# Kernel optimization log

Measured on AMD Instinct MI355X. Metric: run time of the kernel, lower is better.

## Reference

```python
"""Hybrid decoder trunk: DEPTH layers, each = [pre-RMSNorm -> one combined input projection ->
parallel causal token mixers (mLSTM matrix memory | multi-scale causal pooling | differential
attention with QK-norm + rotary) -> per-branch projection to D_MODEL -> per-channel sigmoid-gated
sum -> one output projection -> residual] then [pre-RMSNorm -> SwiGLU FFN -> residual].

Input  x: (BATCH, SEQ, D_MODEL) float32.
Output   : (BATCH, SEQ, D_MODEL) residual stream after DEPTH layers.
"""
import math
import jax, jax.numpy as jnp
from jax import lax
import numpy as np

D_MODEL = 1024
BATCH = 8
SEQ = 4096
DEPTH = 2

M_HEADS = 4
M_DH = D_MODEL // M_HEADS
M_W = M_HEADS * M_DH
M_CHUNK = 128
CONV_W = 4
POOL_WINDOWS = (2, 4, 8, 16)
POOL_GROUPS = 4
POOL_W = D_MODEL
POOL_G = POOL_W // POOL_GROUPS
A_HEADS = 8
A_DK = 64
A_DV = 2 * A_DK
A_QK_W = A_HEADS * 2 * A_DK
A_V_W = A_HEADS * A_DV
Q_BLOCK = 128
ROPE_THETA = 10000.0
N_BRANCH = 3
FF = -(-8 * D_MODEL // (3 * 256)) * 256
NORM_EPS = 1e-6
NEG_BIG = -1e30

SPLIT_SIZES = (M_W, M_W, M_W, M_W, M_HEADS, M_HEADS, POOL_W, A_QK_W, A_QK_W, A_V_W, N_BRANCH * D_MODEL)
N_IN = sum(SPLIT_SIZES)


def rmsnorm(x, g):
    xf = x.astype(jnp.float32)
    y = xf * lax.rsqrt(jnp.mean(xf * xf, axis=-1, keepdims=True) + NORM_EPS)
    return (y * g.astype(jnp.float32)).astype(x.dtype)


def rope(x):
    S, d = x.shape[-2], x.shape[-1]
    half = d // 2
    inv = ROPE_THETA ** (-jnp.arange(half, dtype=jnp.float32) / half)
    ang = jnp.arange(S, dtype=jnp.float32)[:, None] * inv[None, :]
    cos, sin = jnp.cos(ang), jnp.sin(ang)
    xf = x.astype(jnp.float32)
    x1, x2 = xf[..., :half], xf[..., half:]
    return jnp.concatenate([x1 * cos - x2 * sin, x2 * cos + x1 * sin], axis=-1).astype(x.dtype)


def causal_conv(u, w):
    C = u.shape[-1]
    return lax.conv_general_dilated(u, w[:, None, :].astype(u.dtype), window_strides=(1,),
                                    padding=((CONV_W - 1, 0),),
                                    dimension_numbers=('NWC', 'WIO', 'NWC'),
                                    feature_group_count=C)


def mlstm_chunkwise(q, k, v, i_pre, f_pre):
    """Stabilised mLSTM in chunkwise-parallel form.
    q,k,v: (B,H,S,Dh) f32; i_pre,f_pre: (B,H,S) f32. Returns (C_t q_t)/max(|n_t.q_t|,1) as (B,H,S,Dh)."""
    B, H, S, Dh = q.shape
    L = M_CHUNK
    NC = S // L
    q = q.reshape(B, H, NC, L, Dh) * (Dh ** -0.5)
    k = k.reshape(B, H, NC, L, Dh)
    v = v.reshape(B, H, NC, L, Dh)
    li = i_pre.reshape(B, H, NC, L)
    lf = jax.nn.log_sigmoid(f_pre).reshape(B, H, NC, L)
    b = jnp.cumsum(lf, axis=-1)
    g = b[..., -1]
    w_state = g[..., None] - b + li
    m_loc = jnp.max(w_state, axis=-1)
    e_state = jnp.exp(w_state - m_loc[..., None])
    C_loc = jnp.einsum('bhcsk,bhcsv->bhckv', k * e_state[..., None], v)
    n_loc = jnp.einsum('bhcs,bhcsk->bhck', e_state, k)

    def step(carry, inp):
        C, n, m = carry
        g_c, m_c, C_c, n_c = inp
        m_new = jnp.maximum(g_c + m, m_c)
        a = jnp.exp(g_c + m - m_new)
        bb = jnp.exp(m_c - m_new)
        C_new = a[..., None, None] * C + bb[..., None, None] * C_c
        n_new = a[..., None] * n + bb[..., None] * n_c
        return (C_new, n_new, m_new), (C, n, m)

    init = (jnp.zeros((B, H, Dh, Dh), jnp.float32), jnp.zeros((B, H, Dh), jnp.float32),
            jnp.full((B, H), NEG_BIG, jnp.float32))
    xs = (jnp.moveaxis(g, 2, 0), jnp.moveaxis(m_loc, 2, 0), jnp.moveaxis(C_loc, 2, 0), jnp.moveaxis(n_loc, 2, 0))
    _, (C_prev, n_prev, m_prev) = lax.scan(step, init, xs)
    C_prev = jnp.moveaxis(C_prev, 0, 2)
    n_prev = jnp.moveaxis(n_prev, 0, 2)
    m_prev = jnp.moveaxis(m_prev, 0, 2)

    causal = jnp.tril(jnp.ones((L, L), dtype=bool))
    Dm = jnp.where(causal, b[..., :, None] - b[..., None, :] + li[..., None, :], -jnp.inf)
    m_inter = b + m_prev[..., None]
    m_t = jnp.maximum(m_inter, jnp.max(Dm, axis=-1))
    P = jnp.exp(Dm - m_t[..., None])
    Sqk = jnp.einsum('bhcjd,bhcsd->bhcjs', q, k) * P
    inter = jnp.exp(m_inter - m_t)
    num = jnp.einsum('bhcjs,bhcsv->bhcjv', Sqk, v) + inter[..., None] * jnp.einsum('bhcjk,bhckv->bhcjv', q, C_prev)
    den = jnp.sum(Sqk, axis=-1) + inter * jnp.einsum('bhcjk,bhck->bhcj', q, n_prev)
    h = num / jnp.maximum(jnp.abs(den), jnp.exp(-m_t))[..., None]
    return h.reshape(B, H, S, Dh)


def pool_mixer(u, w_pool, scale):
    B, S, _ = u.shape
    uf = u.astype(jnp.float32)
    cs = jnp.concatenate([jnp.zeros((B, 1, POOL_W), jnp.float32), jnp.cumsum(uf, axis=1)], axis=1)
    pos1 = jnp.arange(1, S + 1)
    means = []
    for gi, w in enumerate(POOL_WINDOWS):
        c = cs[..., gi * POOL_G:(gi + 1) * POOL_G]
        lo = jnp.concatenate([jnp.zeros((B, w - 1, POOL_G), jnp.float32), c[:, :S - w + 1]], axis=1)
        cnt = jnp.minimum(pos1, w).astype(jnp.float32)
        means.append((c[:, 1:] - lo) / cnt[None, :, None])
    pooled = jnp.concatenate(means, axis=-1) - uf
    y = jnp.einsum('bsgi,gio->bsgo', pooled.reshape(B, S, POOL_GROUPS, POOL_G),
                   w_pool.astype(jnp.float32)).reshape(B, S, POOL_W)
    return (y * scale.astype(jnp.float32)).astype(u.dtype)


def diff_attention(q, k, v, lam):
    B, H, _, S, dk = q.shape
    nb = S // Q_BLOCK
    qb = jnp.moveaxis(q.reshape(B, H, 2, nb, Q_BLOCK, dk), 3, 0)
    kpos = jnp.arange(S)
    scale = dk ** -0.5

    def block(args):
        q_blk, blk = args
        s = jnp.einsum('bhcqd,bhckd->bhcqk', q_blk, k).astype(jnp.float32) * scale
        qpos = blk * Q_BLOCK + jnp.arange(Q_BLOCK)
        s = jnp.where(kpos[None, :] <= qpos[:, None], s, -jnp.inf)
        p = jax.nn.softmax(s, axis=-1)
        a = p[:, :, 0] - lam * p[:, :, 1]
        return jnp.einsum('bhqk,bhkd->bhqd', a, v.astype(jnp.float32))

    out = lax.map(block, (qb, jnp.arange(nb)))
    return jnp.moveaxis(out, 0, 2).reshape(B, H, S, v.shape[-1]).astype(v.dtype)


def hybrid_mixer(x, layer_idx, g_mix, w_in, b_if, conv_qk, w_m_out, w_pool, pool_scale,
                 g_qk, lam_p, g_diff_head, w_diff_out, w_out):
    B, S, _ = x.shape
    h = rmsnorm(x, g_mix)
    proj = h @ w_in
    mq, mk, mv, mo, mi, mf, pu, aq, ak, av, gate_pre = jnp.split(
        proj, np.cumsum(SPLIT_SIZES)[:-1].tolist(), axis=-1)

    qk = jax.nn.silu(causal_conv(jnp.concatenate([mq, mk], axis=-1), conv_qk))
    mq, mk = jnp.split(qk, 2, axis=-1)

    def heads(t):
        return t.reshape(B, S, M_HEADS, M_DH).transpose(0, 2, 1, 3).astype(jnp.float32)

    i_pre = (mi + b_if[:M_HEADS]).astype(jnp.float32).transpose(0, 2, 1)
    f_pre = (mf + b_if[M_HEADS:]).astype(jnp.float32).transpose(0, 2, 1)
    hm = mlstm_chunkwise(heads(mq), heads(mk), heads(mv), i_pre, f_pre)
    hm = hm.transpose(0, 2, 1, 3).reshape(B, S, M_W).astype(x.dtype)
    y_m = (jax.nn.sigmoid(mo) * hm) @ w_m_out

    y_p = pool_mixer(pu, w_pool, pool_scale)

    q = aq.reshape(B, S, A_HEADS, 2, A_DK).transpose(0, 2, 3, 1, 4)
    k = ak.reshape(B, S, A_HEADS, 2, A_DK).transpose(0, 2, 3, 1, 4)
    q = rope(rmsnorm(q, g_qk[0]))
    k = rope(rmsnorm(k, g_qk[1]))
    v = av.reshape(B, S, A_HEADS, A_DV).transpose(0, 2, 1, 3)
    lam_init = 0.8 - 0.6 * math.exp(-0.3 * layer_idx)
    lp = lam_p.astype(jnp.float32)
    lam = jnp.exp(jnp.sum(lp[0] * lp[1])) - jnp.exp(jnp.sum(lp[2] * lp[3])) + lam_init
    o = diff_attention(q, k, v, lam)
    o = rmsnorm(o, g_diff_head) * (1.0 - lam_init)
    y_a = o.transpose(0, 2, 1, 3).reshape(B, S, A_V_W) @ w_diff_out

    g_m, g_p, g_a = jnp.split(jax.nn.sigmoid(gate_pre), N_BRANCH, axis=-1)
    merged = g_m * y_m + g_p * y_p + g_a * y_a
    return merged @ w_out


def swiglu_ffn(x, g_ffn, w_gate_up, w_down):
    h = rmsnorm(x, g_ffn)
    gate, up = jnp.split(h @ w_gate_up, 2, axis=-1)
    return (jax.nn.silu(gate) * up) @ w_down


def setup_inputs(seed: int = 0) -> dict:
    key = jax.random.key(seed)
    ks = jax.random.split(key, 18)
    f32 = jnp.float32

    def nrm(k, shape, scale):
        return jax.random.normal(k, shape, f32) * scale

    x = nrm(ks[0], (BATCH, SEQ, D_MODEL), 1.0)
    g_mix = 1.0 + nrm(ks[1], (DEPTH, D_MODEL), 0.02)
    w_in = nrm(ks[2], (DEPTH, D_MODEL, N_IN), D_MODEL ** -0.5)
    b_i = nrm(ks[3], (DEPTH, M_HEADS), 0.1)
    b_f = jnp.linspace(3.0, 6.0, M_HEADS, dtype=f32)[None, :] + nrm(ks[4], (DEPTH, M_HEADS), 0.1)
    b_if = jnp.concatenate([b_i, b_f], axis=-1)
    conv_qk = nrm(ks[5], (DEPTH, CONV_W, 2 * M_W), CONV_W ** -0.5)
    w_m_out = nrm(ks[6], (DEPTH, M_W, D_MODEL), M_W ** -0.5)
    w_pool = nrm(ks[7], (DEPTH, POOL_GROUPS, POOL_G, POOL_G), POOL_G ** -0.5)
    pool_scale = 1.0 + nrm(ks[8], (DEPTH, POOL_W), 0.02)
    g_qk = 1.0 + nrm(ks[9], (DEPTH, 2, A_DK), 0.02)
    lam_p = nrm(ks[10], (DEPTH, 4, A_DK), 0.1)
    g_diff_head = 1.0 + nrm(ks[11], (DEPTH, A_DV), 0.02)
    w_diff_out = nrm(ks[12], (DEPTH, A_V_W, D_MODEL), A_V_W ** -0.5)
    w_out = nrm(ks[13], (DEPTH, D_MODEL, D_MODEL), D_MODEL ** -0.5)
    g_ffn = 1.0 + nrm(ks[14], (DEPTH, D_MODEL), 0.02)
    w_gate_up = nrm(ks[15], (DEPTH, D_MODEL, 2 * FF), D_MODEL ** -0.5)
    w_down = nrm(ks[16], (DEPTH, FF, D_MODEL), FF ** -0.5)
    return {"x": x, "g_mix": g_mix, "w_in": w_in, "b_if": b_if, "conv_qk": conv_qk,
            "w_m_out": w_m_out, "w_pool": w_pool, "pool_scale": pool_scale, "g_qk": g_qk,
            "lam_p": lam_p, "g_diff_head": g_diff_head, "w_diff_out": w_diff_out, "w_out": w_out,
            "g_ffn": g_ffn, "w_gate_up": w_gate_up, "w_down": w_down}


def reference(x, g_mix, w_in, b_if, conv_qk, w_m_out, w_pool, pool_scale, g_qk, lam_p,
              g_diff_head, w_diff_out, w_out, g_ffn, w_gate_up, w_down):
    for l in range(DEPTH):
        x = x + hybrid_mixer(x, l, g_mix[l], w_in[l], b_if[l], conv_qk[l], w_m_out[l], w_pool[l],
                             pool_scale[l], g_qk[l], lam_p[l], g_diff_head[l], w_diff_out[l], w_out[l])
        x = x + swiglu_ffn(x, g_ffn[l], w_gate_up[l], w_down[l])
    return x
```

## Files before the change

kernel.hip:

```cpp
#include <hip/hip_runtime.h>
#include <hip/hip_cooperative_groups.h>
#include <cstdio>
#include <cstdint>
namespace cg = cooperative_groups;
namespace pg8 {
#define PG8_LAS __attribute__((address_space(3)))
typedef unsigned short bf16_t;
typedef short bf16x8 __attribute__((ext_vector_type(8)));
typedef float f32x4 __attribute__((ext_vector_type(4)));
typedef unsigned u32x4 __attribute__((ext_vector_type(4)));
constexpr int BM = 256, BK = 64, HALF = 128, HTB = HALF * BK * 2  , STAGE_BYTES = 8 * HTB, NXCD = 8, WGM = 8;

__host__ __device__ __forceinline__ int lds_byte(int r, int c) { const int st = (r >> 4) * 2 + (c >> 5), rr = r & 15, cc = c & 31, ob = rr * 64 + cc * 2; return st * 1024 + (ob ^ (((ob >> 9) & 1) << 5)); }
__host__ __device__ __forceinline__ void stage_rc(int b, int& R, int& C) { const int st = b / 1024, sb = b % 1024, swz = sb ^ (((sb >> 9) & 1) << 5); R = (st >> 1) * 16 + swz / 64; C = (st & 1) * 32 + (swz % 64) / 2; }
__host__ __device__ __forceinline__ int perm32(int rho) { const int n = rho >> 4, i = rho & 15; return 8 * (i >> 2) + 4 * n + (i & 3); }

struct Unit { int pm, pn; };
struct Gemm { const bf16_t* A; const bf16_t* Bt; int M, N, K, lda, a_pn_off; };

struct StaticOrder {
    int nM, nN, nwg, G, c;
    __host__ __device__ void init(int M, int N, int G_, int c_) { nM = M / BM; nN = N / BM; nwg = nM * nN; G = G_; c = c_; }
    __host__ __device__ bool next(int i, Unit& u) const {
        const long L = (long)i * G + c; if (L >= nwg) return false;
        int wgid = (int)L; { const int q = nwg / NXCD, r = nwg % NXCD, xcd = wgid % NXCD, off = wgid / NXCD; wgid = (xcd < r ? xcd * (q + 1) : r * (q + 1) + (xcd - r) * q) + off; }
        const int nig = WGM * nN, gid = wgid / nig, fm = gid * WGM, gsz = (nM - fm) < WGM ? (nM - fm) : WGM;
        u.pm = fm + ((wgid % nig) % gsz); u.pn = (wgid % nig) / gsz; return true;
    }
    __device__ __forceinline__ void a_ready(const Unit&) const {}
    __device__ __forceinline__ void done(const Unit&) const {}
};

typedef float f32x2_t __attribute__((ext_vector_type(2))); typedef __bf16 bf16x2_t __attribute__((ext_vector_type(2)));
__device__ __forceinline__ unsigned cvt_pk_bf16(float lo, float hi) { const f32x2_t v = {lo, hi}; const bf16x2_t b = __builtin_convertvector(v, bf16x2_t); return __builtin_bit_cast(unsigned, b); }
__device__ __forceinline__ float fsigmoid(float x) { return __builtin_amdgcn_rcpf(1.0f + __expf(-x)); }
__device__ __forceinline__ float bflo(unsigned u) { return __uint_as_float(u << 16); }
__device__ __forceinline__ float bfhi(unsigned u) { return __uint_as_float(u & 0xffff0000u); }

struct EpiProj {
    static constexpr bool PERM = true, AFTER_DRAIN = false;
    bf16_t* O; int ldc;
    __device__ __forceinline__ void operator()(const f32x4 (&acc)[2][2][4][2], const Unit& u, int wr, int wc, int fr, int fq) const {
        const bool sg = (u.pn >= 12 && u.pn < 16) || (u.pn >= 32);
        const int row0 = u.pm * BM + wr * 64 + fr, col0 = u.pn * BM + wc * 32 + 8 * fq;
#pragma unroll
        for (int ai = 0; ai < 2; ++ai)
#pragma unroll
            for (int m = 0; m < 4; ++m) { bf16_t* rowp = O + (size_t)(row0 + ai * HALF + m * 16) * ldc + col0;
#pragma unroll
                for (int bj = 0; bj < 2; ++bj) { f32x4 v0 = acc[ai][bj][m][0], v1 = acc[ai][bj][m][1];
                    if (sg) {
#pragma unroll
                        for (int i = 0; i < 4; ++i) { v0[i] = fsigmoid(v0[i]); v1[i] = fsigmoid(v1[i]); } }
                    u32x4 w; w.x = cvt_pk_bf16(v0[0], v0[1]); w.y = cvt_pk_bf16(v0[2], v0[3]); w.z = cvt_pk_bf16(v1[0], v1[1]); w.w = cvt_pk_bf16(v1[2], v1[3]);
                    *(u32x4*)(rowp + bj * HALF) = w; } }
    }
};
struct EpiMerge {
    static constexpr bool PERM = true, AFTER_DRAIN = false;
    bf16_t* O; const bf16_t* Gt; int ld; int first;
    __device__ __forceinline__ void operator()(const f32x4 (&acc)[2][2][4][2], const Unit& u, int wr, int wc, int fr, int fq) const {
        const int row0 = u.pm * BM + wr * 64 + fr, col0 = u.pn * BM + wc * 32 + 8 * fq;
#pragma unroll
        for (int ai = 0; ai < 2; ++ai) {
            u32x4 gv[4][2], pv[4][2];
#pragma unroll
            for (int m = 0; m < 4; ++m)
#pragma unroll
                for (int bj = 0; bj < 2; ++bj) { const size_t ro = (size_t)(row0 + ai * HALF + m * 16) * ld + col0 + bj * HALF;
                    gv[m][bj] = *(const u32x4*)(Gt + ro); pv[m][bj] = first ? (u32x4){0u, 0u, 0u, 0u} : *(const u32x4*)(O + ro); }
#pragma unroll
            for (int m = 0; m < 4; ++m)
#pragma unroll
                for (int bj = 0; bj < 2; ++bj) { const size_t ro = (size_t)(row0 + ai * HALF + m * 16) * ld + col0 + bj * HALF;
                    const f32x4 v0 = acc[ai][bj][m][0], v1 = acc[ai][bj][m][1]; const u32x4 g4 = gv[m][bj], p4 = pv[m][bj];
                    float o[8];
                    o[0] = v0[0] * bflo(g4.x) + bflo(p4.x); o[1] = v0[1] * bfhi(g4.x) + bfhi(p4.x); o[2] = v0[2] * bflo(g4.y) + bflo(p4.y); o[3] = v0[3] * bfhi(g4.y) + bfhi(p4.y);
                    o[4] = v1[0] * bflo(g4.z) + bflo(p4.z); o[5] = v1[1] * bfhi(g4.z) + bfhi(p4.z); o[6] = v1[2] * bflo(g4.w) + bflo(p4.w); o[7] = v1[3] * bfhi(g4.w) + bfhi(p4.w);
                    u32x4 w; w.x = cvt_pk_bf16(o[0], o[1]); w.y = cvt_pk_bf16(o[2], o[3]); w.z = cvt_pk_bf16(o[4], o[5]); w.w = cvt_pk_bf16(o[6], o[7]);
                    *(u32x4*)(O + ro) = w; }
        }
    }
};
struct EpiResid {
    static constexpr bool PERM = false, AFTER_DRAIN = false;
    const float* base; float* out; int ldc;
    __device__ __forceinline__ void operator()(const f32x4 (&acc)[2][2][4][2], const Unit& u, int wr, int wc, int fr, int fq) const {
        const int row0 = u.pm * BM + wr * 64 + fr, col0 = u.pn * BM + wc * 32 + 4 * fq;
#pragma unroll
        for (int ai = 0; ai < 2; ++ai) {
            f32x4 b[4][2][2];
#pragma unroll
            for (int m = 0; m < 4; ++m) { const size_t off = (size_t)(row0 + ai * HALF + m * 16) * ldc + col0;
#pragma unroll
                for (int bj = 0; bj < 2; ++bj)
#pragma unroll
                    for (int n = 0; n < 2; ++n) b[m][bj][n] = *(const f32x4*)(base + off + bj * HALF + n * 16); }
#pragma unroll
            for (int m = 0; m < 4; ++m) { const size_t off = (size_t)(row0 + ai * HALF + m * 16) * ldc + col0;
#pragma unroll
                for (int bj = 0; bj < 2; ++bj)
#pragma unroll
                    for (int n = 0; n < 2; ++n) *(f32x4*)(out + off + bj * HALF + n * 16) = b[m][bj][n] + acc[ai][bj][m][n]; }
        }
    }
};
struct EpiSwiGLU {
    static constexpr bool PERM = true, AFTER_DRAIN = false;
    bf16_t* O; int ldc;
    __device__ __forceinline__ void operator()(const f32x4 (&acc)[2][2][4][2], const Unit& u, int wr, int wc, int fr, int fq) const {
        const int row0 = u.pm * BM + wr * 64 + fr, col0 = u.pn * HALF + wc * 32 + 8 * fq;
#pragma unroll
        for (int ai = 0; ai < 2; ++ai)
#pragma unroll
            for (int m = 0; m < 4; ++m) { bf16_t* rowp = O + (size_t)(row0 + ai * HALF + m * 16) * ldc + col0;
                float o[8];
#pragma unroll
                for (int n = 0; n < 2; ++n)
#pragma unroll
                    for (int i = 0; i < 4; ++i) { const float gt = acc[ai][0][m][n][i], up = acc[ai][1][m][n][i]; o[n * 4 + i] = gt * fsigmoid(gt) * up; }
                u32x4 w; w.x = cvt_pk_bf16(o[0], o[1]); w.y = cvt_pk_bf16(o[2], o[3]); w.z = cvt_pk_bf16(o[4], o[5]); w.w = cvt_pk_bf16(o[6], o[7]);
                *(u32x4*)rowp = w; }
    }
};
template <class Epi, class Sched, bool ALIGN_EPI = false, bool SP2 = false>
__device__ __forceinline__ void gemm_phase(PG8_LAS unsigned char* lds, const Gemm g, const Sched& S, const Epi& E) {
    int tid_ = threadIdx.x; asm volatile("" : "+v"(tid_)); const int tid = tid_, wid = __builtin_amdgcn_readfirstlane(tid >> 6), lane = tid & 63, wr = wid >> 2, wc = wid & 3, fr = lane & 15, fq = lane >> 4;
    const int K = g.K, nt = K / BK;
    unsigned voffA[2], voffB[2];
#pragma unroll
    for (int i = 0; i < 2; ++i) { int R, C; stage_rc(tid * 16 + i * 8192, R, C); const int Rb = Epi::PERM ? ((R & ~31) + perm32(R & 31)) : R;
        voffA[i] = (unsigned)(R * g.lda + C) * 2u; voffB[i] = (unsigned)(Rb * K + C) * 2u; }
    const size_t kstep = (size_t)(BK * 2);
    const size_t hstepA = (size_t)HALF * g.lda * 2, hstepB = (size_t)HALF * K * 2;
    const size_t tstepA = 2 * hstepA, tstepB = 2 * hstepB, pnoffA = (size_t)g.a_pn_off * 2;
    const unsigned ldsw = (unsigned)wid * 1024u;
    const int aoff = lds_byte(wr * 64 + fr, fq * 8), boff = lds_byte(wc * 32 + fr, fq * 8);
#define PG8_SA(b, h) (((b) * 2 + (h)) * HTB)
#define PG8_SB(b, h) ((4 + (b) * 2 + (h)) * HTB)
#define PG8_STAGE(bufoff, gbase, voff) do { _Pragma("unroll") for (int _i = 0; _i < 2; ++_i) \
        __builtin_amdgcn_global_load_lds((const unsigned*)((const char*)(gbase) + (voff)[_i]), (PG8_LAS unsigned*)(lds + (bufoff) + ldsw + _i * 8192), 16, 0, 0); } while (0)
#define PG8_LDA(dst, b, h) do { _Pragma("unroll") for (int m = 0; m < 4; ++m) _Pragma("unroll") for (int k = 0; k < 2; ++k) dst[m][k] = *(const PG8_LAS bf16x8*)(lds + PG8_SA(b, h) + aoff + m * 2048 + k * 1024); } while (0)
#define PG8_LDB(dst, b, h) do { _Pragma("unroll") for (int n = 0; n < 2; ++n) _Pragma("unroll") for (int k = 0; k < 2; ++k) dst[n][k] = *(const PG8_LAS bf16x8*)(lds + PG8_SB(b, h) + boff + n * 2048 + k * 1024); } while (0)
#define PG8_MMA(ai, bj, At, Bt) do { __builtin_amdgcn_s_setprio(1); _Pragma("unroll") for (int m = 0; m < 4; ++m) _Pragma("unroll") for (int n = 0; n < 2; ++n) _Pragma("unroll") for (int k = 0; k < 2; ++k) \
        acc[ai][bj][m][n] = __builtin_amdgcn_mfma_f32_16x16x32_bf16(Bt[n][k], At[m][k], acc[ai][bj][m][n], 0, 0, 0); __builtin_amdgcn_s_setprio(0); } while (0)
#define PG8_WAIT_V(n) asm volatile("s_waitcnt vmcnt(" #n ")" ::: "memory")
#define PG8_WAIT_L(n) asm volatile("s_waitcnt lgkmcnt(" #n ")" ::: "memory")
#define PG8_BAR __builtin_amdgcn_s_barrier()
#define PG8_SCHED __builtin_amdgcn_sched_barrier(0)
    Unit cur, nxt; int ui = 0;
    if (!S.next(0, cur)) return;
    f32x4 acc[2][2][4][2];
#pragma unroll
    for (int a = 0; a < 2; ++a)
#pragma unroll
        for (int b = 0; b < 2; ++b)
#pragma unroll
            for (int m = 0; m < 4; ++m)
#pragma unroll
                for (int n = 0; n < 2; ++n) acc[a][b][m][n] = (f32x4){0.f, 0.f, 0.f, 0.f};
    bf16x8 At[4][2], B0[2][2], B1[2][2];
    const char* cA = (const char*)g.A + (size_t)cur.pm * tstepA + (size_t)cur.pn * pnoffA; const char* cB = (const char*)g.Bt + (size_t)cur.pn * tstepB;
    S.a_ready(cur);
    if constexpr (SP2) {
        PG8_STAGE(PG8_SB(0, 0), cB, voffB); PG8_STAGE(PG8_SB(0, 1), cB + hstepB, voffB); PG8_STAGE(PG8_SA(0, 0), cA, voffA); PG8_STAGE(PG8_SA(0, 1), cA + hstepA, voffA);
        if (wr == 1) PG8_BAR;
        PG8_WAIT_V(2); PG8_BAR;
        PG8_STAGE(PG8_SB(1, 0), cB + kstep, voffB); PG8_STAGE(PG8_SA(1, 0), cA + kstep, voffA); PG8_STAGE(PG8_SB(1, 1), cB + hstepB + kstep, voffB);
        PG8_WAIT_V(6); PG8_BAR;
    } else {
        PG8_STAGE(PG8_SB(0, 0), cB, voffB); PG8_STAGE(PG8_SA(0, 0), cA, voffA); PG8_STAGE(PG8_SB(0, 1), cB + hstepB, voffB); PG8_STAGE(PG8_SA(0, 1), cA + hstepA, voffA);
        if (wr == 1) PG8_BAR;
        PG8_WAIT_V(4); PG8_BAR;
        PG8_STAGE(PG8_SB(1, 0), cB + kstep, voffB); PG8_STAGE(PG8_SA(1, 0), cA + kstep, voffA); PG8_STAGE(PG8_SB(1, 1), cB + hstepB + kstep, voffB);
        PG8_WAIT_V(6); PG8_BAR;
    }
    for (;;) {
        const bool has_next = S.next(ui + 1, nxt);
        const char* nA = has_next ? (const char*)g.A + (size_t)nxt.pm * tstepA + (size_t)nxt.pn * pnoffA : cA; const char* nB = has_next ? (const char*)g.Bt + (size_t)nxt.pn * tstepB : cB;
        for (int t = 0; t < nt; t += 2) {
            const bool last = (t == nt - 2);
            const char* a1 = cA + (size_t)(t + 1) * kstep;
            const char* a2 = last ? nA : cA + (size_t)(t + 2) * kstep; const char* b2 = last ? nB : cB + (size_t)(t + 2) * kstep;
            const char* a3 = a2 + kstep; const char* b3 = b2 + kstep;
            if (last && has_next) S.a_ready(nxt);
            if constexpr (SP2) {
            PG8_LDB(B0, 0, 0); PG8_LDB(B1, 0, 1); PG8_SCHED; PG8_LDA(At, 0, 0); PG8_STAGE(PG8_SA(1, 1), a1 + hstepA, voffA);
            PG8_WAIT_V(8); PG8_WAIT_L(0); PG8_BAR; PG8_MMA(0, 0, At, B0); PG8_MMA(0, 1, At, B1); PG8_BAR; PG8_SCHED;
            PG8_LDA(At, 0, 1); PG8_STAGE(PG8_SB(0, 0), b2, voffB); PG8_STAGE(PG8_SB(0, 1), b2 + hstepB, voffB); PG8_STAGE(PG8_SA(0, 0), a2, voffA);
            PG8_WAIT_V(8); PG8_WAIT_L(0); PG8_BAR; PG8_MMA(1, 0, At, B0); PG8_MMA(1, 1, At, B1); PG8_BAR; PG8_SCHED;
            PG8_LDB(B0, 1, 0); PG8_LDB(B1, 1, 1); PG8_SCHED; PG8_LDA(At, 1, 0); PG8_STAGE(PG8_SA(0, 1), a2 + hstepA, voffA);
            PG8_WAIT_V(8); PG8_WAIT_L(0); PG8_BAR; PG8_MMA(0, 0, At, B0); PG8_MMA(0, 1, At, B1); PG8_BAR; PG8_SCHED;
            PG8_LDA(At, 1, 1); PG8_STAGE(PG8_SB(1, 0), b3, voffB); PG8_STAGE(PG8_SB(1, 1), b3 + hstepB, voffB); PG8_STAGE(PG8_SA(1, 0), a3, voffA);
            PG8_WAIT_V(8); PG8_WAIT_L(0); PG8_BAR; PG8_MMA(1, 0, At, B0); PG8_MMA(1, 1, At, B1); PG8_BAR; PG8_SCHED;
            } else {
            PG8_LDB(B0, 0, 0); PG8_SCHED; PG8_LDA(At, 0, 0); PG8_STAGE(PG8_SA(1, 1), a1 + hstepA, voffA);
            PG8_WAIT_L(8); PG8_BAR; PG8_WAIT_L(0); PG8_MMA(0, 0, At, B0); PG8_BAR; PG8_SCHED;
            PG8_LDB(B1, 0, 1); PG8_STAGE(PG8_SB(0, 0), b2, voffB);
            PG8_BAR; PG8_WAIT_L(0); PG8_MMA(0, 1, At, B1); PG8_BAR;
            PG8_LDA(At, 0, 1); PG8_STAGE(PG8_SA(0, 0), a2, voffA);
            PG8_BAR; PG8_WAIT_L(0); PG8_MMA(1, 0, At, B0); PG8_BAR; PG8_SCHED;
            PG8_STAGE(PG8_SB(0, 1), b2 + hstepB, voffB);
            PG8_WAIT_V(6); PG8_BAR; PG8_MMA(1, 1, At, B1); PG8_BAR;
            PG8_LDB(B0, 1, 0); PG8_SCHED; PG8_LDA(At, 1, 0); PG8_STAGE(PG8_SA(0, 1), a2 + hstepA, voffA);
            PG8_WAIT_L(8); PG8_BAR; PG8_WAIT_L(0); PG8_MMA(0, 0, At, B0); PG8_BAR; PG8_SCHED;
            PG8_LDB(B1, 1, 1); PG8_STAGE(PG8_SB(1, 0), b3, voffB);
            PG8_BAR; PG8_WAIT_L(0); PG8_MMA(0, 1, At, B1); PG8_BAR;
            PG8_LDA(At, 1, 1); PG8_STAGE(PG8_SA(1, 0), a3, voffA);
            PG8_BAR; PG8_WAIT_L(0); PG8_MMA(1, 0, At, B0); PG8_BAR; PG8_SCHED;
            PG8_STAGE(PG8_SB(1, 1), b3 + hstepB, voffB);
            PG8_WAIT_V(6); PG8_BAR; PG8_MMA(1, 1, At, B1); PG8_BAR;
            }
        }
        if constexpr (ALIGN_EPI) { if (wr == 0) PG8_BAR; }
        if constexpr (!Epi::AFTER_DRAIN) { E(acc, cur, wr, wc, fr, fq); S.done(cur); }
        if (!has_next) break;
#pragma unroll
        for (int a = 0; a < 2; ++a)
#pragma unroll
            for (int b = 0; b < 2; ++b)
#pragma unroll
                for (int m = 0; m < 4; ++m)
#pragma unroll
                    for (int n = 0; n < 2; ++n) acc[a][b][m][n] = (f32x4){0.f, 0.f, 0.f, 0.f};
        cur = nxt; cA = nA; cB = nB; ++ui;
        if constexpr (ALIGN_EPI) { if (wr == 1) PG8_BAR; }
    }
    PG8_WAIT_V(0);
    if constexpr (!ALIGN_EPI) { if (wr == 0) PG8_BAR; }
    PG8_BAR;
    if constexpr (Epi::AFTER_DRAIN) { E.fused(acc, cur, wr, wc, fr, fq, lds, wid, lane); S.done(cur); }
#undef PG8_SA
#undef PG8_SB
#undef PG8_STAGE
#undef PG8_LDA
#undef PG8_LDB
#undef PG8_MMA
#undef PG8_WAIT_V
#undef PG8_WAIT_L
#undef PG8_BAR
#undef PG8_SCHED
}
}

#define LAS __attribute__((address_space(3)))
typedef unsigned short bf16_t;
typedef short bf16x8 __attribute__((ext_vector_type(8)));
typedef short s16x4 __attribute__((ext_vector_type(4)));
typedef float f32x4 __attribute__((ext_vector_type(4)));
typedef unsigned u32x4 __attribute__((ext_vector_type(4)));
typedef unsigned u32x2 __attribute__((ext_vector_type(2)));
using pg8::cvt_pk_bf16; using pg8::bflo; using pg8::bfhi; using pg8::fsigmoid;

constexpr int DM = 1024, NBATCH = 8, SEQ = 4096, TT = NBATCH * SEQ, NIN = 11272, NP = 11264, FF = 2816;
constexpr int GB = 4, TG = GB * SEQ, NGRP = NBATCH / GB;
constexpr int NBH = GB * 4;
constexpr int LDS_BYTES = 147456;
constexpr int NTHR = 512;
constexpr int C_MQ = 0, C_MK = 1024, C_MV = 2048, C_MO = 3072, C_PU = 4096, C_AQ = 5120, C_AK = 6144, C_AV = 7168, C_GT = 8192;
constexpr size_t MiB = 1u << 20;
constexpr size_t WS_ROPE = 1 * MiB;
constexpr size_t WS_WIN = 2 * MiB, WS_WMO = 24 * MiB, WS_WPOOL = 26 * MiB, WS_WDIFF = 27 * MiB, WS_WOUT = 29 * MiB, WS_WGU = 31 * MiB, WS_WDN = 42 * MiB;
constexpr size_t WS_GIF = 48 * MiB;
constexpr size_t WS_MV = 48 * MiB + 512 * 1024;
constexpr size_t WS_NST = 49 * MiB;
constexpr size_t WS_HN = 50 * MiB;
constexpr size_t WS_CST = 82 * MiB;
constexpr size_t WS_PROJ = 146 * MiB;
constexpr size_t WS_END = 498 * MiB;

__device__ __forceinline__ int my_tid() { int t = threadIdx.x; asm volatile("" : "+v"(t)); return t; }
__device__ __forceinline__ float wave_sum(float v) {
#pragma unroll
    for (int o = 1; o < 64; o <<= 1) v += __shfl_xor(v, o);
    return v;
}
__device__ __forceinline__ float wave_max(float v) {
#pragma unroll
    for (int o = 1; o < 64; o <<= 1) v = fmaxf(v, __shfl_xor(v, o));
    return v;
}
typedef short v4i16_t __attribute__((ext_vector_type(4)));
__device__ __forceinline__ s16x4 vtr(const LAS char* p) { return __builtin_bit_cast(s16x4, __builtin_amdgcn_ds_read_tr16_b64_v4i16((LAS v4i16_t*)p)); }
__device__ __forceinline__ bf16x8 trfrag(const LAS char* base, int pitch, int k0, int n0, int lane) {
    const int g = lane >> 4, q = (lane & 15) >> 2, p = lane & 3;
    const LAS char* a = base + (k0 + 4 * g + q) * pitch + (n0 + 4 * p) * 2;
    const s16x4 lo = vtr(a), hi = vtr(a + 16 * pitch);
    return (bf16x8){lo[0], lo[1], lo[2], lo[3], hi[0], hi[1], hi[2], hi[3]};
}
__device__ __forceinline__ bf16x8 rowfrag(const LAS char* base, int pitch, int r0, int c0, int lane) {
    return *(const LAS bf16x8*)(base + (r0 + (lane & 15)) * pitch + (c0 + 8 * (lane >> 4)) * 2);
}
__device__ __forceinline__ bf16x8 rowfrag_perm(const LAS char* base, int pitch, int r0, int c0, int lane) {
    const LAS char* a = base + (r0 + (lane & 15)) * pitch + (c0 + 4 * (lane >> 4)) * 2;
    const s16x4 lo = *(const LAS s16x4*)a, hi = *(const LAS s16x4*)(a + 32);
    return (bf16x8){lo[0], lo[1], lo[2], lo[3], hi[0], hi[1], hi[2], hi[3]};
}
__device__ __forceinline__ f32x4 mfma16(bf16x8 a, bf16x8 b, f32x4 c) { return __builtin_amdgcn_mfma_f32_16x16x32_bf16(a, b, c, 0, 0, 0); }
__device__ __forceinline__ void unpack8(const u32x4 v, float (&f)[8]) {
    f[0] = bflo(v.x); f[1] = bfhi(v.x); f[2] = bflo(v.y); f[3] = bfhi(v.y); f[4] = bflo(v.z); f[5] = bfhi(v.z); f[6] = bflo(v.w); f[7] = bfhi(v.w);
}
__device__ __forceinline__ u32x4 pack8(const float (&f)[8]) {
    u32x4 w; w.x = cvt_pk_bf16(f[0], f[1]); w.y = cvt_pk_bf16(f[2], f[3]); w.z = cvt_pk_bf16(f[4], f[5]); w.w = cvt_pk_bf16(f[6], f[7]); return w;
}
#define LDS_WAIT() asm volatile("s_waitcnt lgkmcnt(0)" ::: "memory")
#define BAR_LDS() do { asm volatile("s_waitcnt lgkmcnt(0)" ::: "memory"); __builtin_amdgcn_s_barrier(); asm volatile("" ::: "memory"); } while (0)

struct Args { const float* in[16]; float* out; unsigned char* ws; int ph_lo, ph_hi; };
#define XB_TMO      128
#define XB_XCNT(j)  (256  + 64 * (j))
#define XB_XSUB(j)  (1280 + 64 * (j))
#define XB_XGEN(j)  (2304 + 64 * (j))
#define XB_TOP      3328
#define XB_TOPGEN   3392
#define XCD_BAR_WORDS 3456
#define XB_SPIN_CAP (1u << 18)

__device__ __forceinline__ unsigned xb_ld(unsigned* p)              { return __hip_atomic_load(p, __ATOMIC_RELAXED, __HIP_MEMORY_SCOPE_AGENT); }
__device__ __forceinline__ unsigned xb_add(unsigned* p, unsigned v) { return __hip_atomic_fetch_add(p, v, __ATOMIC_RELAXED, __HIP_MEMORY_SCOPE_AGENT); }
__device__ __forceinline__ unsigned xb_xcc_id() { return (unsigned)__builtin_amdgcn_s_getreg((3 << 11) | 20) & 0xFu; }
#define XB_SPIN(cond, bar) do { unsigned _sp = 0; while (cond) { __builtin_amdgcn_s_sleep(1); \
    if ((++_sp & 255u) == 0u) { if (xb_ld(&(bar)[XB_TMO])) break; if (_sp > XB_SPIN_CAP) { atomicAdd(&(bar)[XB_TMO], 1u); break; } } } } while (0)

struct XcdBarrier {
    unsigned* bar; unsigned x;
    volatile LAS unsigned* st;
};

__device__ __forceinline__ XcdBarrier xcd_barrier_post(unsigned* bar, volatile LAS unsigned* st) {
    XcdBarrier b; b.bar = bar; b.x = xb_xcc_id(); b.st = st;
    if (threadIdx.x == 0) (void)xb_add(&bar[XB_XCNT(b.x)], 1u);
    return b;
}
__device__ __forceinline__ void xcd_barrier_complete(unsigned* bar, unsigned x, unsigned& nloc, unsigned& nx) {
    const unsigned G = gridDim.x * gridDim.y * gridDim.z;
    unsigned sum, cnt, mine, sp = 0u;
    for (;;) {
        sum = 0u; cnt = 0u; mine = 0u;
#pragma unroll
        for (unsigned j = 0; j < 16; ++j) { const unsigned c = xb_ld(&bar[XB_XCNT(j)]); sum += c; cnt += (c > 0u) ? 1u : 0u; mine = (j == x) ? c : mine; }
        if (sum == G) break;
        __builtin_amdgcn_s_sleep(1);
        if ((++sp & 255u) == 0u) { if (xb_ld(&bar[XB_TMO])) break; if (sp > XB_SPIN_CAP) { atomicAdd(&bar[XB_TMO], 1u); break; } }
    }
    nloc = mine > 0u ? mine : 1u; nx = cnt > 0u ? cnt : 1u;
}

__device__ __forceinline__ void xcd_barrier(const XcdBarrier& b) {
    asm volatile("s_waitcnt vmcnt(0)" ::: "memory");
    __syncthreads();
    if (threadIdx.x == 0) {
        unsigned* bar = b.bar;
        __builtin_amdgcn_s_waitcnt(0);
        unsigned nloc = b.st[0], nx = b.st[1];
        if (nloc == 0u) { xcd_barrier_complete(bar, b.x, nloc, nx); b.st[0] = nloc; b.st[1] = nx; }
        const unsigned old = xb_add(&bar[XB_XSUB(b.x)], 1u);
        const unsigned gen = old / nloc;
        if (old + 1u == (gen + 1u) * nloc) {
            __builtin_amdgcn_fence(__ATOMIC_RELEASE, "agent");
            asm volatile("s_waitcnt vmcnt(0)" ::: "memory");
            const unsigned og = xb_add(&bar[XB_TOP], 1u);
            const unsigned tg = og / nx;
            if (og + 1u == (tg + 1u) * nx) xb_add(&bar[XB_TOPGEN], 1u);
            else XB_SPIN(xb_ld(&bar[XB_TOPGEN]) == tg, bar);
            __builtin_amdgcn_fence(__ATOMIC_ACQUIRE, "agent");
            xb_add(&bar[XB_XGEN(b.x)], 1u);
            asm volatile("s_waitcnt vmcnt(0)" ::: "memory");
        } else {
            XB_SPIN(xb_ld(&bar[XB_XGEN(b.x)]) == gen, bar);
            __builtin_amdgcn_fence(__ATOMIC_ACQUIRE, "agent");
            asm volatile("s_waitcnt vmcnt(0)" ::: "memory");
        }
    }
    __syncthreads();
}


__device__ __forceinline__ void cvt_item(const float* W, int ldw, int k0, int srccol0, bf16_t* WT, int K, int dstrow0, const float* rowscale, LAS float* scr, int lane) {
    float wv[32];
#pragma unroll
    for (int i = 0; i < 32; ++i) { const int kk = 2 * i + (lane >> 5); wv[i] = W[(size_t)(k0 + kk) * ldw + srccol0 + (lane & 31)]; }
#pragma unroll
    for (int i = 0; i < 32; ++i) { const int kk = 2 * i + (lane >> 5); scr[kk * 33 + (lane & 31)] = wv[i]; }
    LDS_WAIT();
    const int c = lane & 7;
#pragma unroll
    for (int j = 0; j < 4; ++j) { const int n = (lane >> 3) + 8 * j; const LAS float* s = scr + (8 * c) * 33 + n;
        const float sc = rowscale ? rowscale[n] : 1.0f;
        u32x4 o; o.x = cvt_pk_bf16(s[0 * 33] * sc, s[1 * 33] * sc); o.y = cvt_pk_bf16(s[2 * 33] * sc, s[3 * 33] * sc); o.z = cvt_pk_bf16(s[4 * 33] * sc, s[5 * 33] * sc); o.w = cvt_pk_bf16(s[6 * 33] * sc, s[7 * 33] * sc);
        *(u32x4*)(WT + (size_t)(dstrow0 + n) * K + k0 + 8 * c) = o; }
    LDS_WAIT();
}
__device__ __forceinline__ void phase_weights(const Args& a, int l, LAS unsigned char* lds) {
    const int tid = my_tid(), lane = tid & 63, wave = tid >> 6;
    LAS float* scr = (LAS float*)(lds + wave * 8704);
    const int gw = blockIdx.x * 8 + wave, NGW = gridDim.x * 8;
    unsigned char* ws = a.ws;
    const float* w_in = a.in[2] + (size_t)l * DM * NIN;
    const float* w_mo = a.in[5] + (size_t)l * DM * DM;
    const float* w_pool = a.in[6] + (size_t)l * 4 * 256 * 256;
    const float* pscale = a.in[7] + (size_t)l * DM;
    const float* w_diff = a.in[11] + (size_t)l * DM * DM;
    const float* w_out = a.in[12] + (size_t)l * DM * DM;
    const float* w_gu = a.in[14] + (size_t)l * DM * 2 * FF;
    const float* w_dn = a.in[15] + (size_t)l * FF * DM;
    constexpr int I0 = 16 * (NP / 32), I1 = 16 * 32, I2 = 4 * 4 * 8, I3 = I1, I4 = I1, I5 = 16 * (2 * FF / 32), I6 = (FF / 64) * 32;
    constexpr int NIT = I0 + I1 + I2 + I3 + I4 + I5 + I6;
    for (int it = gw; it < NIT; it += NGW) {
        int r = it;
        if (r < I0) { const int nb = r % (NP / 32), kb = r / (NP / 32), n0 = nb * 32; cvt_item(w_in, NIN, kb * 64, n0 < 4096 ? n0 : n0 + 8, (bf16_t*)(ws + WS_WIN), DM, n0, nullptr, scr, lane); continue; } r -= I0;
        if (r < I1) { const int nb = r % 32, kb = r / 32; cvt_item(w_mo, DM, kb * 64, nb * 32, (bf16_t*)(ws + WS_WMO), DM, nb * 32, nullptr, scr, lane); continue; } r -= I1;
        if (r < I2) { const int g = r / 32, q = r % 32, nb = q % 8, kb = q / 8; cvt_item(w_pool + g * 65536, 256, kb * 64, nb * 32, (bf16_t*)(ws + WS_WPOOL), 256, g * 256 + nb * 32, pscale + g * 256 + nb * 32, scr, lane); continue; } r -= I2;
        if (r < I3) { const int nb = r % 32, kb = r / 32; cvt_item(w_diff, DM, kb * 64, nb * 32, (bf16_t*)(ws + WS_WDIFF), DM, nb * 32, nullptr, scr, lane); continue; } r -= I3;
        if (r < I4) { const int nb = r % 32, kb = r / 32; cvt_item(w_out, DM, kb * 64, nb * 32, (bf16_t*)(ws + WS_WOUT), DM, nb * 32, nullptr, scr, lane); continue; } r -= I4;
        if (r < I5) { const int nb = r % (2 * FF / 32), kb = r / (2 * FF / 32), n0 = nb * 32, pn = n0 >> 8, wi = n0 & 255;
            const int sc0 = wi < 128 ? 128 * pn + wi : FF + 128 * pn + (wi - 128);
            cvt_item(w_gu, 2 * FF, kb * 64, sc0, (bf16_t*)(ws + WS_WGU), DM, n0, nullptr, scr, lane); continue; } r -= I5;
        { const int nb = r % 32, kb = r / 32; cvt_item(w_dn, DM, kb * 64, nb * 32, (bf16_t*)(ws + WS_WDN), FF, nb * 32, nullptr, scr, lane); }
    }
    if (l == 0) {
        float2* tab = (float2*)(ws + WS_ROPE);
        for (int e = blockIdx.x * NTHR + tid; e < SEQ * 32; e += gridDim.x * NTHR) {
            const int pos = e >> 5, i = e & 31;
            double inv = 1.0; const double rr = 0.74989420933245582730;
            for (int j = 0; j < i; ++j) inv *= rr;
            const double t2 = inv * inv; double cs = 1.0, sn = inv, tc = 1.0, tsn = inv;
#pragma unroll
            for (int n = 1; n <= 12; ++n) { tc *= -t2 / (double)((2 * n - 1) * (2 * n)); cs += tc; tsn *= -t2 / (double)((2 * n) * (2 * n + 1)); sn += tsn; }
            double zr = 1.0, zi = 0.0, br = cs, bi = sn;
            for (int b = 0; b < 12; ++b) { if ((pos >> b) & 1) { const double nr = zr * br - zi * bi, ni = zr * bi + zi * br; zr = nr; zi = ni; } const double sr = br * br - bi * bi, si = 2.0 * br * bi; br = sr; bi = si; }
            tab[e] = make_float2((float)zr, (float)zi);
        }
    }
}

template <bool GATES>
__device__ __forceinline__ void phase_norm(const float* x, const float* gain, bf16_t* hn, int nrows, const float* w_in_l, const float* bif, float* gif, LAS unsigned char* lds) {
    const int tid = my_tid(), lane = tid & 63, wave = tid >> 6;
    LAS float* wif = (LAS float*)lds;
    f32x4 wr[GATES ? 8 : 1][4];
    if (GATES) {
        float wt[16];
#pragma unroll
        for (int i = 0; i < 16; ++i) { const int idx = tid + NTHR * i, k = idx >> 3, e = idx & 7; wt[i] = w_in_l[(size_t)k * NIN + 4096 + e]; }
#pragma unroll
        for (int i = 0; i < 16; ++i) { const int idx = tid + NTHR * i, k = idx >> 3, e = idx & 7; wif[e * 1024 + k] = wt[i]; }
        __syncthreads();
#pragma unroll
        for (int e = 0; e < 8; ++e)
#pragma unroll
            for (int j = 0; j < 4; ++j) wr[e][j] = *(const LAS f32x4*)(wif + e * 1024 + 4 * lane + 256 * j);
    }
    const int gw = blockIdx.x * 8 + wave, NGW = gridDim.x * 8;
    f32x4 gv[4];
#pragma unroll
    for (int j = 0; j < 4; ++j) gv[j] = *(const f32x4*)(gain + 4 * lane + 256 * j);
    f32x4 v[4], nx[4];
    if (gw < nrows) { const f32x4* xr = (const f32x4*)(x + (size_t)gw * DM) + lane;
#pragma unroll
        for (int j = 0; j < 4; ++j) nx[j] = xr[64 * j]; }
    for (int row = gw; row < nrows; row += NGW) {
        float ss = 0.f;
#pragma unroll
        for (int j = 0; j < 4; ++j) v[j] = nx[j];
        if (row + NGW < nrows) { const f32x4* xr = (const f32x4*)(x + (size_t)(row + NGW) * DM) + lane;
#pragma unroll
            for (int j = 0; j < 4; ++j) nx[j] = xr[64 * j]; }
#pragma unroll
        for (int j = 0; j < 4; ++j) ss += (v[j].x * v[j].x + v[j].y * v[j].y) + (v[j].z * v[j].z + v[j].w * v[j].w);
        const float rstd = 1.0f / sqrtf(wave_sum(ss) * (1.0f / DM) + 1e-6f);
        u32x2* o8 = (u32x2*)(hn + (size_t)row * DM) + lane;
#pragma unroll
        for (int j = 0; j < 4; ++j) { v[j] = v[j] * rstd * gv[j]; u32x2 w; w.x = cvt_pk_bf16(v[j].x, v[j].y); w.y = cvt_pk_bf16(v[j].z, v[j].w); o8[64 * j] = w; }
        if (GATES) {
            float ga[8];
#pragma unroll
            for (int e = 0; e < 8; ++e) { float s = 0.f;
#pragma unroll
                for (int j = 0; j < 4; ++j) { const f32x4 w = wr[e][j]; s += (v[j].x * w.x + v[j].y * w.y) + (v[j].z * w.z + v[j].w * w.w); }
                ga[e] = s; }
            float h4[4], h2[2], h1;
            { const bool up = (lane & 32) != 0;
#pragma unroll
              for (int i = 0; i < 4; ++i) { const float mine = up ? ga[4 + i] : ga[i], other = up ? ga[i] : ga[4 + i]; h4[i] = mine + __shfl_xor(other, 32); } }
            { const bool up = (lane & 16) != 0;
#pragma unroll
              for (int i = 0; i < 2; ++i) { const float mine = up ? h4[2 + i] : h4[i], other = up ? h4[i] : h4[2 + i]; h2[i] = mine + __shfl_xor(other, 16); } }
            { const bool up = (lane & 8) != 0; const float mine = up ? h2[1] : h2[0], other = up ? h2[0] : h2[1]; h1 = mine + __shfl_xor(other, 8); }
            h1 += __shfl_xor(h1, 4); h1 += __shfl_xor(h1, 2); h1 += __shfl_xor(h1, 1);
            if ((lane & 7) == 0) {
                const int e = 4 * (lane >> 5) + 2 * ((lane >> 4) & 1) + ((lane >> 3) & 1);
                const float pre = h1 + bif[e];
                gif[(size_t)row * 8 + e] = (e < 4) ? pre : (fminf(pre, 0.f) - log1pf(__expf(-fabsf(pre))));
            }
        }
    }
    __syncthreads();
}

constexpr int PIT = 544;
constexpr int XOFF = 0, YOFF = 128 * PIT, VECOFF = 2 * 128 * PIT;
__device__ __forceinline__ void load_plain(LAS char* dst, const bf16_t* src, size_t gpitch, int tid) {
#pragma unroll
    for (int i = 0; i < 8; ++i) { const int id = tid + NTHR * i, row = id >> 5, cc = id & 31;
        const u32x4 v = *(const u32x4*)(src + (size_t)row * gpitch + cc * 8);
        *(LAS u32x4*)(dst + row * PIT + cc * 16) = v; }
}
__device__ __forceinline__ void load_plain_issue(u32x4 (&pre)[8], const bf16_t* src, size_t gpitch, int tid) {
#pragma unroll
    for (int i = 0; i < 8; ++i) { const int id = tid + NTHR * i, row = id >> 5, cc = id & 31; pre[i] = *(const u32x4*)(src + (size_t)row * gpitch + cc * 8); }
}
__device__ __forceinline__ void load_plain_commit(LAS char* dst, const u32x4 (&pre)[8], int tid) {
#pragma unroll
    for (int i = 0; i < 8; ++i) { const int id = tid + NTHR * i, row = id >> 5, cc = id & 31; *(LAS u32x4*)(dst + row * PIT + cc * 16) = pre[i]; }
}
__device__ __forceinline__ void load_conv_issue(u32x4 (&rw)[11], const bf16_t* src, int pos0, int tid) {
    const int cg = tid & 31, r0 = (tid >> 5) * 8;
#pragma unroll
    for (int j = 0; j < 11; ++j) { const int rr = r0 - 3 + j;
        if (j >= 3 || pos0 + rr >= 0) rw[j] = *(const u32x4*)(src + (ptrdiff_t)rr * NP + cg * 8); else rw[j] = (u32x4){0u, 0u, 0u, 0u}; }
}
__device__ __forceinline__ void load_conv_finish(LAS char* dst, const u32x4 (&rw)[11], const float* cw  , const LAS float* rowscale, float cscale, int tid) {
    const int cg = tid & 31, r0 = (tid >> 5) * 8;
    float w[4][8];
#pragma unroll
    for (int j = 0; j < 4; ++j) { const f32x4 a = *(const f32x4*)(cw + j * 2048 + cg * 8), b = *(const f32x4*)(cw + j * 2048 + cg * 8 + 4);
        w[j][0] = a.x; w[j][1] = a.y; w[j][2] = a.z; w[j][3] = a.w; w[j][4] = b.x; w[j][5] = b.y; w[j][6] = b.z; w[j][7] = b.w; }
    float sc8[8];
#pragma unroll
    for (int r = 0; r < 8; ++r) sc8[r] = rowscale ? rowscale[r0 + r] : cscale;
    float u[3][8];
#pragma unroll
    for (int j = 0; j < 3; ++j) unpack8(rw[j], u[j]);
#pragma unroll
    for (int r = 0; r < 8; ++r) {
        float x[8]; unpack8(rw[3 + r], x);
        const float sc = sc8[r];
        float o[8];
#pragma unroll
        for (int e = 0; e < 8; ++e) { const float cv = (w[0][e] * u[0][e] + w[1][e] * u[1][e]) + (w[2][e] * u[2][e] + w[3][e] * x[e]); o[e] = cv * fsigmoid(cv) * sc;
            u[0][e] = u[1][e]; u[1][e] = u[2][e]; u[2][e] = x[e]; }
        *(LAS u32x4*)(dst + (r0 + r) * PIT + cg * 16) = pack8(o);
    }
}
__device__ __forceinline__ void load_conv(LAS char* dst, const bf16_t* src, int pos0, const float* cw, const LAS float* rowscale, float cscale, int tid) {
    u32x4 rw[11]; load_conv_issue(rw, src, pos0, tid); load_conv_finish(dst, rw, cw, rowscale, cscale, tid);
}
__device__ __forceinline__ void load_gates(LAS float* vec, const float* gif, int t0, int h, int tid) {
    LAS float* li = vec; LAS float* bc = vec + 128; LAS float* tot = vec + 256;
    const int lane = tid & 63;
    float v = 0.f;
    if (tid < 128) { const float liv = gif[(size_t)(t0 + tid) * 8 + h]; v = gif[(size_t)(t0 + tid) * 8 + 4 + h]; li[tid] = liv;
#pragma unroll
        for (int o = 1; o < 64; o <<= 1) { const float uu = __shfl_up(v, o); if (lane >= o) v += uu; }
        if (tid == 63) tot[0] = v; }
    __syncthreads();
    if (tid < 128) { if (tid >= 64) v += tot[0]; bc[tid] = v; }
}

__device__ __forceinline__ void m1_item(LAS char* lds, const bf16_t* proj, const float* gif, bf16_t* Cst, float* nst, float* gch, float* mloc, const float* convw, int bhl, int c) {
    const int tid = my_tid(), lane = tid & 63, wid = __builtin_amdgcn_readfirstlane(tid >> 6), g = lane >> 4, fr = lane & 15;
    const int bl = bhl >> 2, h = bhl & 3, item = bhl * 32 + c, t0 = bl * SEQ + c * 128;
    LAS char* X = lds + XOFF; LAS char* Y = lds + YOFF; LAS float* vec = (LAS float*)(lds + VECOFF);
    LAS float* li = vec; LAS float* bc = vec + 128; LAS float* es = vec + 272;
    load_gates(vec, gif, t0, h, tid);
    __syncthreads();
    const float gtot = bc[127];
    const float w0 = gtot - bc[lane] + li[lane], w1 = gtot - bc[lane + 64] + li[lane + 64];
    const float ml = wave_max(fmaxf(w0, w1));
    if (tid < 128) es[tid] = __expf(gtot - bc[tid] + li[tid] - ml);
    if (tid == 0) { gch[item] = gtot; mloc[item] = ml; }
    __syncthreads();
    { u32x4 pv[8]; load_plain_issue(pv, proj + (size_t)t0 * NP + C_MV + h * 256, NP, tid);
      load_conv(X, proj + (size_t)t0 * NP + C_MK + h * 256, c * 128, convw + 1024 + h * 256, es, 1.0f, tid);
      load_plain_commit(Y, pv, tid); }
    __syncthreads();
    { float sn = 0.f; const LAS char* xc = X + ((tid >> 8) * 64) * PIT + (tid & 255) * 2;
#pragma unroll 16
        for (int r = 0; r < 64; ++r) sn += __uint_as_float((unsigned)(*(const LAS unsigned short*)(xc + r * PIT)) << 16);
        vec[400 + tid] = sn; }
    bf16_t* Co = Cst + (size_t)item * 65536;
#pragma unroll 1
    for (int hk = 0; hk < 2; ++hk) {
        f32x4 acc[2][8];
#pragma unroll
        for (int i = 0; i < 2; ++i)
#pragma unroll
            for (int j = 0; j < 8; ++j) acc[i][j] = (f32x4){0.f, 0.f, 0.f, 0.f};
        const LAS char* Xh = X + hk * 256;
#pragma unroll 1
        for (int t = 0; t < 4; ++t) {
            const bf16x8 v0 = trfrag(Y, PIT, 32 * t, 16 * (2 * wid), lane), v1 = trfrag(Y, PIT, 32 * t, 16 * (2 * wid + 1), lane);
            bf16x8 kf[8];
#pragma unroll
            for (int kb = 0; kb < 8; ++kb) kf[kb] = trfrag(Xh, PIT, 32 * t, 16 * kb, lane);
            __builtin_amdgcn_sched_barrier(0);
#pragma unroll
            for (int kb = 0; kb < 8; ++kb) { acc[0][kb] = mfma16(v0, kf[kb], acc[0][kb]); acc[1][kb] = mfma16(v1, kf[kb], acc[1][kb]); }
        }
#pragma unroll
        for (int i = 0; i < 2; ++i)
#pragma unroll
            for (int kb = 0; kb < 8; ++kb) { u32x2 w; w.x = cvt_pk_bf16(acc[i][kb][0], acc[i][kb][1]); w.y = cvt_pk_bf16(acc[i][kb][2], acc[i][kb][3]);
                *(u32x2*)(Co + (size_t)(128 * hk + 16 * kb + fr) * 256 + 16 * (2 * wid + i) + 4 * g) = w; }
    }
    __syncthreads();
    if (tid < 256) nst[(size_t)item * 256 + tid] = vec[400 + tid] + vec[656 + tid];
    __syncthreads();
}

__device__ __forceinline__ void phase_scan(bf16_t* Cst, float* nst, const float* gch, const float* mloc, float* mprev) {
    const int tid = my_tid();
    for (int i = blockIdx.x * NTHR + tid; i < NBH * 8192 + NBH * 256; i += gridDim.x * NTHR) {
        if (i < NBH * 8192) {
            const int bh = i >> 13, e8 = i & 8191;
            float st[8];
#pragma unroll
            for (int e = 0; e < 8; ++e) st[e] = 0.f;
            float m = -1e30f;
            for (int c0 = 0; c0 < 32; c0 += 8) {
                u32x4 ld[8];
#pragma unroll
                for (int j = 0; j < 8; ++j) ld[j] = *(const u32x4*)(Cst + ((size_t)(bh * 32 + c0 + j) * 65536 + e8 * 8));
#pragma unroll
                for (int j = 0; j < 8; ++j) { const int c = c0 + j; const float gc = gch[bh * 32 + c], mc = mloc[bh * 32 + c];
                    const float mn = fmaxf(gc + m, mc), aa = __expf(gc + m - mn), bb = __expf(mc - mn);
                    float lc[8]; unpack8(ld[j], lc);
                    *(u32x4*)(Cst + ((size_t)(bh * 32 + c) * 65536 + e8 * 8)) = pack8(st);
#pragma unroll
                    for (int e = 0; e < 8; ++e) st[e] = aa * st[e] + bb * lc[e];
                    if (e8 == 0) mprev[bh * 32 + c] = m;
                    m = mn; }
            }
        } else {
            const int j = i - NBH * 8192, bh = j >> 8, k = j & 255;
            float st = 0.f, m = -1e30f;
            for (int c = 0; c < 32; ++c) { const float gc = gch[bh * 32 + c], mc = mloc[bh * 32 + c];
                const float mn = fmaxf(gc + m, mc), aa = __expf(gc + m - mn), bb = __expf(mc - mn);
                const size_t o = (size_t)(bh * 32 + c) * 256 + k; const float lc = nst[o]; nst[o] = st; st = aa * st + bb * lc; m = mn; }
        }
    }
}

__device__ __forceinline__ void m3_item(LAS char* lds, bf16_t* proj, const float* gif, const bf16_t* Cst, const float* nst, const float* mprev, const float* convw, int bhl, int c) {
    const int tid = my_tid(), lane = tid & 63, wid = __builtin_amdgcn_readfirstlane(tid >> 6), g = lane >> 4, fr = lane & 15;
    const int bl = bhl >> 2, h = bhl & 3, item = bhl * 32 + c, t0 = bl * SEQ + c * 128;
    LAS char* X = lds + XOFF; LAS char* Y = lds + YOFF; LAS float* vec = (LAS float*)(lds + VECOFF);
    LAS float* li = vec; LAS float* bc = vec + 128; LAS float* npv = vec + 272;
    { u32x4 rq[11], rk[11];
      load_conv_issue(rq, proj + (size_t)t0 * NP + C_MQ + h * 256, c * 128, tid);
      load_conv_issue(rk, proj + (size_t)t0 * NP + C_MK + h * 256, c * 128, tid);
      const float npl = (tid < 256) ? nst[(size_t)item * 256 + tid] : 0.f;
      load_gates(vec, gif, t0, h, tid);
      if (tid < 256) npv[tid] = npl;
      load_conv_finish(X, rq, convw + h * 256, nullptr, 0.0625f, tid);
      load_conv_finish(Y, rk, convw + 1024 + h * 256, nullptr, 1.0f, tid); }
    __syncthreads();
    const int j0 = 16 * wid, jj = j0 + fr;
    bf16x8 pf[4]; float den, inter, mt;
    u32x4 pre[8];
    load_plain_issue(pre, Cst + (size_t)item * 65536, 256, tid);
    {
        f32x4 S[8];
#pragma unroll
        for (int sb = 0; sb < 8; ++sb) S[sb] = (f32x4){0.f, 0.f, 0.f, 0.f};
#pragma unroll 1
        for (int t = 0; t < 8; ++t) { const bf16x8 qb = rowfrag(X, PIT, j0, 32 * t, lane);
            bf16x8 kf[8];
#pragma unroll
            for (int sb = 0; sb < 8; ++sb) kf[sb] = rowfrag(Y, PIT, 16 * sb, 32 * t, lane);
            __builtin_amdgcn_sched_barrier(0);
#pragma unroll
            for (int sb = 0; sb < 8; ++sb) S[sb] = mfma16(kf[sb], qb, S[sb]); }
        float qn = 0.f;
        { const LAS char* qr = X + jj * PIT + (64 * g) * 2;
#pragma unroll 2
            for (int i = 0; i < 8; ++i) { const u32x4 v = *(const LAS u32x4*)(qr + 16 * i); float f[8]; unpack8(v, f);
                const f32x4 n0 = *(const LAS f32x4*)(npv + 64 * g + 8 * i), n1 = *(const LAS f32x4*)(npv + 64 * g + 8 * i + 4);
                qn += (f[0] * n0.x + f[1] * n0.y) + (f[2] * n0.z + f[3] * n0.w) + (f[4] * n1.x + f[5] * n1.y) + (f[6] * n1.z + f[7] * n1.w); } }
        qn += __shfl_xor(qn, 16); qn += __shfl_xor(qn, 32);
        const float bj = bc[jj], mp = mprev[item];
        float rmax = -INFINITY;
#pragma unroll
        for (int sb = 0; sb < 8; ++sb) { const f32x4 b4 = *(const LAS f32x4*)(bc + 16 * sb + 4 * g), l4 = *(const LAS f32x4*)(li + 16 * sb + 4 * g);
#pragma unroll
            for (int r = 0; r < 4; ++r) { const int s = 16 * sb + 4 * g + r; const float dm = (s <= jj) ? (bj - b4[r] + l4[r]) : -INFINITY; rmax = fmaxf(rmax, dm); } }
        rmax = fmaxf(rmax, __shfl_xor(rmax, 16)); rmax = fmaxf(rmax, __shfl_xor(rmax, 32));
        const float minter = bj + mp; mt = fmaxf(minter, rmax); inter = __expf(minter - mt);
        den = 0.f;
#pragma unroll
        for (int sb = 0; sb < 8; ++sb) { const f32x4 b4 = *(const LAS f32x4*)(bc + 16 * sb + 4 * g), l4 = *(const LAS f32x4*)(li + 16 * sb + 4 * g);
#pragma unroll
            for (int r = 0; r < 4; ++r) { const int s = 16 * sb + 4 * g + r; const float p = (s <= jj) ? __expf(bj - b4[r] + l4[r] - mt) : 0.f; const float v = S[sb][r] * p; S[sb][r] = v; den += v; } }
        den += __shfl_xor(den, 16); den += __shfl_xor(den, 32);
        den += inter * qn;
#pragma unroll
        for (int t = 0; t < 4; ++t) { u32x4 w; w.x = cvt_pk_bf16(S[2 * t][0], S[2 * t][1]); w.y = cvt_pk_bf16(S[2 * t][2], S[2 * t][3]); w.z = cvt_pk_bf16(S[2 * t + 1][0], S[2 * t + 1][1]); w.w = cvt_pk_bf16(S[2 * t + 1][2], S[2 * t + 1][3]); pf[t] = __builtin_bit_cast(bf16x8, w); }
    }
    f32x4 acc[16];
#pragma unroll
    for (int j = 0; j < 16; ++j) acc[j] = (f32x4){0.f, 0.f, 0.f, 0.f};
#pragma unroll 1
    for (int half = 0; half < 2; ++half) {
        __syncthreads();
        load_plain_commit(Y, pre, tid);
        if (half == 0) load_plain_issue(pre, Cst + (size_t)item * 65536 + 32768, 256, tid);
        else load_plain_issue(pre, proj + (size_t)t0 * NP + C_MV + h * 256, NP, tid);
        __syncthreads();
#pragma unroll 1
        for (int t = 0; t < 4; ++t) { const bf16x8 qb = rowfrag_perm(X, PIT, j0, half * 128 + 32 * t, lane);
#pragma unroll
            for (int hb = 0; hb < 2; ++hb) {
                bf16x8 cf[8];
#pragma unroll
                for (int nb = 0; nb < 8; ++nb) cf[nb] = trfrag(Y, PIT, 32 * t, 16 * (8 * hb + nb), lane);
                __builtin_amdgcn_sched_barrier(0);
#pragma unroll
                for (int nb = 0; nb < 8; ++nb) acc[8 * hb + nb] = mfma16(cf[nb], qb, acc[8 * hb + nb]); } }
    }
#pragma unroll
    for (int nb = 0; nb < 16; ++nb) acc[nb] = acc[nb] * inter;
    __syncthreads();
    load_plain_commit(X, pre, tid);
    __syncthreads();
#pragma unroll
    for (int t = 0; t < 4; ++t) if (2 * t <= wid) {
        bf16x8 vf[16];
#pragma unroll
        for (int nb = 0; nb < 16; ++nb) vf[nb] = trfrag(X, PIT, 32 * t, 16 * nb, lane);
        __builtin_amdgcn_sched_barrier(0);
#pragma unroll
        for (int nb = 0; nb < 16; ++nb) acc[nb] = mfma16(vf[nb], pf[t], acc[nb]); }
    const float rdn = 1.0f / fmaxf(fabsf(den), __expf(-mt));
    bf16_t* op = proj + (size_t)(t0 + jj) * NP + C_MO + h * 256 + 4 * g;
    u32x2 sgv[16];
#pragma unroll
    for (int nb = 0; nb < 16; ++nb) sgv[nb] = *(const u32x2*)(op + 16 * nb);
#pragma unroll
    for (int nb = 0; nb < 16; ++nb) { const u32x2 sg = sgv[nb];
        u32x2 w; w.x = cvt_pk_bf16(acc[nb][0] * rdn * bflo(sg.x), acc[nb][1] * rdn * bfhi(sg.x)); w.y = cvt_pk_bf16(acc[nb][2] * rdn * bflo(sg.y), acc[nb][3] * rdn * bfhi(sg.y));
        *(u32x2*)(op + 16 * nb) = w; }
    __syncthreads();
}

__device__ __forceinline__ void phase_qkprep(bf16_t* proj, const float* gqk  , const float2* rope) {
    const int tid = my_tid(), lane = tid & 63, wave = tid >> 6;
    const int gw = blockIdx.x * 8 + wave, NGW = gridDim.x * 8;
    const int grp = lane >> 2, u = lane & 3;
    for (int it = gw; it < TG * 2; it += NGW) {
        const int row = it >> 1, which = it & 1, pos = row & (SEQ - 1);
        bf16_t* p = proj + (size_t)row * NP + (which ? C_AK : C_AQ) + grp * 64 + 8 * u;
        const u32x4 a = *(const u32x4*)p, b = *(const u32x4*)(p + 32);
        float x1[8], x2[8]; unpack8(a, x1); unpack8(b, x2);
        float ss = 0.f;
#pragma unroll
        for (int e = 0; e < 8; ++e) ss += x1[e] * x1[e] + x2[e] * x2[e];
        ss += __shfl_xor(ss, 1); ss += __shfl_xor(ss, 2);
        const float rstd = 1.0f / sqrtf(ss * (1.0f / 64.0f) + 1e-6f) * (which ? 1.0f : 0.125f * 1.4426950408889634f);
        const float* gq = gqk + which * 64 + 8 * u;
        const float2* cs = rope + (size_t)pos * 32 + 8 * u;
        float o1[8], o2[8];
#pragma unroll
        for (int e = 0; e < 8; ++e) { const float y1 = x1[e] * rstd * gq[e], y2 = x2[e] * rstd * gq[32 + e]; const float2 t = cs[e]; o1[e] = y1 * t.x - y2 * t.y; o2[e] = y2 * t.x + y1 * t.y; }
        *(u32x4*)p = pack8(o1); *(u32x4*)(p + 32) = pack8(o2);
    }
}
__device__ __forceinline__ void phase_pool(const bf16_t* proj, bf16_t* pooled) {
    const int tid = my_tid();
    for (int idx = blockIdx.x * NTHR + tid; idx < (TG / 16) * 128; idx += gridDim.x * NTHR) {
        const int cgi = idx & 127, seg = idx >> 7, r0 = seg * 16, pos0 = r0 & (SEQ - 1), w = 2 << (cgi >> 5);
        const bf16_t* src = proj + (size_t)r0 * NP + C_PU + cgi * 8;
        float sum[8];
#pragma unroll
        for (int e = 0; e < 8; ++e) sum[e] = 0.f;
        if (pos0 > 0) for (int j = 1; j < w; ++j) { float f[8]; unpack8(*(const u32x4*)(src - (ptrdiff_t)j * NP), f);
#pragma unroll
            for (int e = 0; e < 8; ++e) sum[e] += f[e]; }
        for (int r = 0; r < 16; ++r) {
            float f[8]; unpack8(*(const u32x4*)(src + (ptrdiff_t)r * NP), f);
            const int pos = pos0 + r;
            if (r >= 1 && pos - w >= 0) { float o[8]; unpack8(*(const u32x4*)(src + (ptrdiff_t)(r - w) * NP), o);
#pragma unroll
                for (int e = 0; e < 8; ++e) sum[e] -= o[e]; }
            const float rc = 1.0f / (float)(pos + 1 < w ? pos + 1 : w);
            float out[8];
#pragma unroll
            for (int e = 0; e < 8; ++e) { sum[e] += f[e]; out[e] = sum[e] * rc - f[e]; }
            *(u32x4*)(pooled + (size_t)(r0 + r) * DM + cgi * 8) = pack8(out);
        }
    }
}

constexpr int APIT = 288, ATILE = 64 * APIT, ABUF = 2 * ATILE;
__device__ __forceinline__ void attn_qkexp(const LAS char* Kb, int k0, int q0, int wid, int lane, int g, int qpos, const bf16x8 (&qf)[2][2], const f32x4 negM, bf16x8 (&pf)[2][2]) {
    f32x4 s[2][4];
    {
        bf16x8 kf[2][4][2];
#pragma unroll
        for (int c = 0; c < 2; ++c)
#pragma unroll
            for (int kb = 0; kb < 4; ++kb)
#pragma unroll
                for (int ks = 0; ks < 2; ++ks) kf[c][kb][ks] = rowfrag(Kb, APIT, 16 * kb, c * 64 + 32 * ks, lane);
        __builtin_amdgcn_sched_barrier(0);
#pragma unroll
        for (int c = 0; c < 2; ++c)
#pragma unroll
            for (int kb = 0; kb < 4; ++kb) s[c][kb] = mfma16(kf[c][kb][0], qf[c][0], negM);
#pragma unroll
        for (int c = 0; c < 2; ++c)
#pragma unroll
            for (int kb = 0; kb < 4; ++kb) s[c][kb] = mfma16(kf[c][kb][1], qf[c][1], s[c][kb]);
    }
    if (k0 + 63 > q0 + 16 * wid) {
#pragma unroll
        for (int c = 0; c < 2; ++c)
#pragma unroll
            for (int kb = 0; kb < 4; ++kb)
#pragma unroll
                for (int r = 0; r < 4; ++r) if (k0 + 16 * kb + 4 * g + r > qpos) s[c][kb][r] = -INFINITY;
    }
#pragma unroll
    for (int c = 0; c < 2; ++c) {
#pragma unroll
        for (int kb = 0; kb < 4; ++kb)
#pragma unroll
            for (int r = 0; r < 4; ++r) s[c][kb][r] = __builtin_amdgcn_exp2f(s[c][kb][r]);
#pragma unroll
        for (int tt = 0; tt < 2; ++tt) { u32x4 w; w.x = cvt_pk_bf16(s[c][2 * tt][0], s[c][2 * tt][1]); w.y = cvt_pk_bf16(s[c][2 * tt][2], s[c][2 * tt][3]);
            w.z = cvt_pk_bf16(s[c][2 * tt + 1][0], s[c][2 * tt + 1][1]); w.w = cvt_pk_bf16(s[c][2 * tt + 1][2], s[c][2 * tt + 1][3]); pf[c][tt] = __builtin_bit_cast(bf16x8, w); }
    }
}
__device__ __forceinline__ void attn_pv(const LAS char* Vb, int lane, const bf16x8 (&pf)[2][2], const bf16x8 onesf, f32x4 (&O)[2][8], f32x4 (&Oe)[2]) {
    bf16x8 va[8], vb[8];
#pragma unroll
    for (int nb = 0; nb < 8; ++nb) va[nb] = trfrag(Vb, APIT, 0, 16 * nb, lane);
#pragma unroll
    for (int nb = 0; nb < 8; ++nb) vb[nb] = trfrag(Vb, APIT, 32, 16 * nb, lane);
    __builtin_amdgcn_sched_barrier(0);
    Oe[0] = mfma16(onesf, pf[0][0], Oe[0]); Oe[1] = mfma16(onesf, pf[1][0], Oe[1]);
#pragma unroll
    for (int nb = 0; nb < 8; ++nb) { O[0][nb] = mfma16(va[nb], pf[0][0], O[0][nb]); O[1][nb] = mfma16(va[nb], pf[1][0], O[1][nb]); }
    Oe[0] = mfma16(onesf, pf[0][1], Oe[0]); Oe[1] = mfma16(onesf, pf[1][1], Oe[1]);
#pragma unroll
    for (int nb = 0; nb < 8; ++nb) { O[0][nb] = mfma16(vb[nb], pf[0][1], O[0][nb]); O[1][nb] = mfma16(vb[nb], pf[1][1], O[1][nb]); }
}
__device__ __forceinline__ void attn_step_fast(const LAS char* Kb, const LAS char* Vb, int lane, const bf16x8 (&qf)[2][2], const f32x4 negM, const bf16x8 onesf, f32x4 (&O)[2][8], f32x4 (&Oe)[2]) {
    f32x4 s0[4], s1[4];
    bf16x8 p0[2], p1[2];
    {
        bf16x8 kf[2][4][2];
#pragma unroll
        for (int c = 0; c < 2; ++c)
#pragma unroll
            for (int kb = 0; kb < 4; ++kb)
#pragma unroll
                for (int ks = 0; ks < 2; ++ks) kf[c][kb][ks] = rowfrag(Kb, APIT, 16 * kb, c * 64 + 32 * ks, lane);
        __builtin_amdgcn_sched_barrier(0);
#pragma unroll
        for (int kb = 0; kb < 4; ++kb) s0[kb] = mfma16(kf[0][kb][0], qf[0][0], negM);
#pragma unroll
        for (int kb = 0; kb < 4; ++kb) s0[kb] = mfma16(kf[0][kb][1], qf[0][1], s0[kb]);
        __builtin_amdgcn_sched_barrier(0);
#pragma unroll
        for (int kb = 0; kb < 4; ++kb) s1[kb] = mfma16(kf[1][kb][0], qf[1][0], negM);
#pragma unroll
        for (int kb = 0; kb < 4; ++kb) s1[kb] = mfma16(kf[1][kb][1], qf[1][1], s1[kb]);
    }
#define ATT_EXPPACK(S, P) do { \
        _Pragma("unroll") for (int kb = 0; kb < 4; ++kb) _Pragma("unroll") for (int r = 0; r < 4; ++r) S[kb][r] = __builtin_amdgcn_exp2f(S[kb][r]); \
        _Pragma("unroll") for (int tt = 0; tt < 2; ++tt) { u32x4 w; w.x = cvt_pk_bf16(S[2 * tt][0], S[2 * tt][1]); w.y = cvt_pk_bf16(S[2 * tt][2], S[2 * tt][3]); \
            w.z = cvt_pk_bf16(S[2 * tt + 1][0], S[2 * tt + 1][1]); w.w = cvt_pk_bf16(S[2 * tt + 1][2], S[2 * tt + 1][3]); P[tt] = __builtin_bit_cast(bf16x8, w); } } while (0)
    ATT_EXPPACK(s0, p0);
#pragma unroll
    for (int i = 0; i < 8; ++i) { __builtin_amdgcn_sched_group_barrier(0x008, 1, 0); __builtin_amdgcn_sched_group_barrier(0x002, 3, 0); }
    __builtin_amdgcn_sched_barrier(0);
    bf16x8 va[8], vb[8];
#pragma unroll
    for (int nb = 0; nb < 8; ++nb) va[nb] = trfrag(Vb, APIT, 0, 16 * nb, lane);
#pragma unroll
    for (int nb = 0; nb < 8; ++nb) vb[nb] = trfrag(Vb, APIT, 32, 16 * nb, lane);
    __builtin_amdgcn_sched_barrier(0);
    Oe[0] = mfma16(onesf, p0[0], Oe[0]);
#pragma unroll
    for (int nb = 0; nb < 8; ++nb) O[0][nb] = mfma16(va[nb], p0[0], O[0][nb]);
    Oe[0] = mfma16(onesf, p0[1], Oe[0]);
#pragma unroll
    for (int nb = 0; nb < 8; ++nb) O[0][nb] = mfma16(vb[nb], p0[1], O[0][nb]);
    ATT_EXPPACK(s1, p1);
#pragma unroll
    for (int i = 0; i < 18; ++i) { __builtin_amdgcn_sched_group_barrier(0x008, 1, 0); __builtin_amdgcn_sched_group_barrier(0x002, 2, 0); }
    __builtin_amdgcn_sched_barrier(0);
    Oe[1] = mfma16(onesf, p1[0], Oe[1]);
#pragma unroll
    for (int nb = 0; nb < 8; ++nb) O[1][nb] = mfma16(va[nb], p1[0], O[1][nb]);
    Oe[1] = mfma16(onesf, p1[1], Oe[1]);
#pragma unroll
    for (int nb = 0; nb < 8; ++nb) O[1][nb] = mfma16(vb[nb], p1[1], O[1][nb]);
#undef ATT_EXPPACK
}
__device__ __forceinline__ void attn_item(LAS char* lds, bf16_t* proj, int bl, int h, int qb, float lam, float oscale, const float* gdh, float smax) {
    const int tid = my_tid(), lane = tid & 63, wid = __builtin_amdgcn_readfirstlane(tid >> 6), g = lane >> 4, fr = lane & 15;
    const size_t rowbase = (size_t)bl * SEQ; const int q0 = qb * 128, qpos = q0 + 16 * wid + fr;
    bf16_t* qp = proj + (rowbase + qpos) * NP + C_AQ + h * 128;
    bf16x8 qf[2][2];
#pragma unroll
    for (int c = 0; c < 2; ++c)
#pragma unroll
        for (int ks = 0; ks < 2; ++ks) qf[c][ks] = *(const bf16x8*)(qp + c * 64 + 32 * ks + 8 * g);
    f32x4 O[2][8], Oe[2];
#pragma unroll
    for (int c = 0; c < 2; ++c) { Oe[c] = (f32x4){0.f, 0.f, 0.f, 0.f};
#pragma unroll
        for (int nb = 0; nb < 8; ++nb) O[c][nb] = (f32x4){0.f, 0.f, 0.f, 0.f}; }
    const f32x4 negM = (f32x4){-smax, -smax, -smax, -smax};
    const short one16 = (fr == 0) ? (short)0x3F80 : (short)0;
    const bf16x8 onesf = (bf16x8){one16, one16, one16, one16, one16, one16, one16, one16};
    const int NT = 2 * (qb + 1);
    const int sr0 = tid >> 4, sc = tid & 15;
    const bf16_t* kg = proj + (rowbase + sr0) * NP + C_AK + h * 128 + sc * 8;
    const bf16_t* vg = proj + (rowbase + sr0) * NP + C_AV + h * 128 + sc * 8;
    const int soff = sr0 * APIT + sc * 16;
    u32x4 kr[2], vr[2];
#define ATT_LOAD(tile) do { _Pragma("unroll") for (int i = 0; i < 2; ++i) { kr[i] = *(const u32x4*)(kg + (size_t)(64 * (tile) + 32 * i) * NP); vr[i] = *(const u32x4*)(vg + (size_t)(64 * (tile) + 32 * i) * NP); } } while (0)
#define ATT_STORE(buf) do { LAS char* nb_ = lds + (buf) * ABUF; _Pragma("unroll") for (int i = 0; i < 2; ++i) { *(LAS u32x4*)(nb_ + soff + 32 * i * APIT) = kr[i]; *(LAS u32x4*)(nb_ + ATILE + soff + 32 * i * APIT) = vr[i]; } } while (0)
    ATT_LOAD(0); ATT_STORE(0);
    __syncthreads();
    const int qmaxw = q0 + 16 * wid + 15;
    int t = 0;
    for (; t < NT - 2; ++t) {
        ATT_LOAD(t + 1);
        const LAS char* Kb = lds + (t & 1) * ABUF;
#if ATT_FAST
        attn_step_fast(Kb, Kb + ATILE, lane, qf, negM, onesf, O, Oe);
#else
        { bf16x8 pq[2][2]; attn_qkexp(Kb, 64 * t, q0, wid, lane, g, qpos, qf, negM, pq); attn_pv(Kb + ATILE, lane, pq, onesf, O, Oe); }
#endif
        ATT_STORE((t + 1) & 1);
        BAR_LDS();
    }
    bf16x8 pf[2][2];
    for (; t < NT; ++t) {
        const int k0 = 64 * t;
        if (t + 1 < NT) ATT_LOAD(t + 1);
        if (k0 <= qmaxw) {
            const LAS char* Kb = lds + (t & 1) * ABUF;
            attn_qkexp(Kb, k0, q0, wid, lane, g, qpos, qf, negM, pf);
            attn_pv(Kb + ATILE, lane, pf, onesf, O, Oe);
        }
        if (t + 1 < NT) ATT_STORE((t + 1) & 1);
        BAR_LDS();
    }
#undef ATT_LOAD
#undef ATT_STORE
    const float l0 = __shfl(Oe[0][0], fr), l1 = __shfl(Oe[1][0], fr);
    const float r0 = 1.0f / l0, r1 = lam / l1;
    float ss = 0.f;
#pragma unroll
    for (int nb = 0; nb < 8; ++nb)
#pragma unroll
        for (int r = 0; r < 4; ++r) { const float o = O[0][nb][r] * r0 - O[1][nb][r] * r1; O[0][nb][r] = o; ss += o * o; }
    ss += __shfl_xor(ss, 16); ss += __shfl_xor(ss, 32);
    const float rstd = 1.0f / sqrtf(ss * (1.0f / 128.0f) + 1e-6f) * oscale;
    f32x4 ggv[8];
#pragma unroll
    for (int nb = 0; nb < 8; ++nb) ggv[nb] = *(const f32x4*)(gdh + 16 * nb + 4 * g);
#pragma unroll
    for (int nb = 0; nb < 8; ++nb) { const f32x4 gg = ggv[nb];
        u32x2 w; w.x = cvt_pk_bf16(O[0][nb][0] * rstd * gg.x, O[0][nb][1] * rstd * gg.y); w.y = cvt_pk_bf16(O[0][nb][2] * rstd * gg.z, O[0][nb][3] * rstd * gg.w);
        *(u32x2*)(qp + (C_PU - C_AQ) + 16 * nb + 4 * g) = w; }
}

#ifndef PH_ONLY
#define PH_ONLY -1
#endif
#define PHO(n) (PH_ONLY < 0 || PH_ONLY == (n))
#ifndef PROJ_ALIGN
#define PROJ_ALIGN true
#endif
#ifndef ATT_FAST
#define ATT_FAST 1
#endif
#ifndef DUP_K
#define DUP_K -1
#endif
__global__ void __launch_bounds__(NTHR, 2) fwd_kernel(Args a) {
    extern __shared__ __attribute__((aligned(16))) unsigned char lds_raw[];
    LAS unsigned char* lds = (LAS unsigned char*)lds_raw;
    cg::grid_group grid = cg::this_grid();
    unsigned char* ws = a.ws;
    bf16_t* proj = (bf16_t*)(ws + WS_PROJ);
    bf16_t* hn = (bf16_t*)(ws + WS_HN);
    bf16_t* Cst = (bf16_t*)(ws + WS_CST);
    float* gif = (float*)(ws + WS_GIF);
    float* gch = (float*)(ws + WS_MV); float* mloc = gch + 512; float* mprev = gch + 1024;
    float* nst = (float*)(ws + WS_NST);
    const int G = gridDim.x, bx = blockIdx.x;
    unsigned* barw = (unsigned*)ws;
    volatile LAS unsigned* bst = (volatile LAS unsigned*)(lds + LDS_BYTES - 64);
    if (threadIdx.x < 2) bst[threadIdx.x] = 0u;
    if (bx == 0) for (int i = threadIdx.x; i < XCD_BAR_WORDS; i += NTHR) barw[i] = 0u;
    __syncthreads();
    XcdBarrier xb; xb.bar = barw; xb.x = 0; xb.st = bst;
    bool xb_ready = false;
    for (int ph = a.ph_lo; ph < a.ph_hi; ++ph) {
        const int l = ph / 18, idx = ph % 18;
        const float* xsrc = (l == 0) ? a.in[0] : a.out;
        if (PHO(0) && idx == 0) {
            phase_weights(a, l, lds);
        } else if (idx <= 14) {
            const int grp = (idx - 1) / 7, k = (idx - 1) % 7;
            const size_t rowoff = (size_t)grp * TG;
            if (PHO(1) && k == 0) {
                for (int rep = 0; rep < (DUP_K == 0 ? 2 : 1); ++rep)
                phase_norm<true>(xsrc + rowoff * DM, a.in[1] + l * DM, hn, TG, a.in[2] + (size_t)l * DM * NIN, a.in[3] + l * 8, gif, lds);
            } else if (PHO(2) && k == 1) {
                pg8::Gemm gm{hn, (const bf16_t*)(ws + WS_WIN), TG, NP, DM, DM, 0}; pg8::StaticOrder S; S.init(TG, NP, G, bx);
                pg8::EpiProj E{proj, NP};
                for (int rep = 0; rep < (DUP_K == 1 ? 2 : 1); ++rep)
                pg8::gemm_phase<pg8::EpiProj, pg8::StaticOrder, PROJ_ALIGN, true>(lds, gm, S, E);
            } else if (PHO(3) && k == 2) {
                const float* convw = a.in[4] + (size_t)l * 4 * 2048;
                for (int rep = 0; rep < (DUP_K == 2 ? 2 : 1); ++rep)
                for (int it = bx; it < NBH * 32; it += G) m1_item((LAS char*)lds, proj, gif, Cst, nst, gch, mloc, convw, it >> 5, it & 31);
                phase_qkprep(proj, a.in[8] + l * 128, (const float2*)(ws + WS_ROPE));
                phase_pool(proj, hn);
            } else if (PHO(4) && k == 3) {
                phase_scan(Cst, nst, gch, mloc, mprev);
                const float* lp = a.in[9] + l * 256;
                float s01 = 0.f, s23 = 0.f;
                for (int i = 0; i < 64; ++i) { s01 += lp[i] * lp[64 + i]; s23 += lp[128 + i] * lp[192 + i]; }
                float mgq = 0.f, mgk = 0.f; { const float* gq = a.in[8] + l * 128; for (int i = 0; i < 64; ++i) { mgq = fmaxf(mgq, fabsf(gq[i])); mgk = fmaxf(mgk, fabsf(gq[64 + i])); } }
                const float smax = 64.0f * mgq * mgk * (0.125f * 1.4426950408889634f) * 1.01f + 0.25f;
                const float lam_init = 0.8f - 0.6f * expf(-0.3f * (float)l);
                const float lam = expf(s01) - expf(s23) + lam_init;
                for (int rep = 0; rep < (DUP_K == 3 ? 2 : 1); ++rep)
                for (int i = bx; i < GB * 8 * 32; i += G) {
                    const int r = i >> 8, j = i & 255, x = j & 7, y = j >> 3, bh = x + 8 * r, qb = (r & 1) ? 31 - y : y;
                    attn_item((LAS char*)lds, proj, bh >> 3, bh & 7, qb, lam, 1.0f - lam_init, a.in[10] + l * 128, smax);
                }
            } else if (PHO(5) && k == 4) {
                const float* convw = a.in[4] + (size_t)l * 4 * 2048;
                for (int it = bx; it < NBH * 32; it += G) m3_item((LAS char*)lds, proj, gif, Cst, nst, mprev, convw, it >> 5, it & 31);
            } else if (PHO(6) && k == 5) {
#pragma unroll 1
                for (int brr = 0; brr < (DUP_K == 5 ? 6 : 3); ++brr) { const int br = brr % 3;
                    pg8::Gemm gm; gm.M = TG; gm.N = DM;
                    if (br == 0) { gm.A = proj + C_MO; gm.Bt = (const bf16_t*)(ws + WS_WMO); gm.K = DM; gm.lda = NP; gm.a_pn_off = 0; }
                    else if (br == 1) { gm.A = hn; gm.Bt = (const bf16_t*)(ws + WS_WPOOL); gm.K = 256; gm.lda = DM; gm.a_pn_off = 256; }
                    else { gm.A = proj + C_PU; gm.Bt = (const bf16_t*)(ws + WS_WDIFF); gm.K = DM; gm.lda = NP; gm.a_pn_off = 0; }
                    pg8::StaticOrder S; S.init(TG, DM, G, bx);
                    pg8::EpiMerge E{proj + C_MQ, proj + C_GT + br * DM, NP, br == 0 ? 1 : 0};
                    pg8::gemm_phase<pg8::EpiMerge, pg8::StaticOrder, true, true>(lds, gm, S, E);
                }
            } else if (PHO(7)) {
                pg8::Gemm gm{proj + C_MQ, (const bf16_t*)(ws + WS_WOUT), TG, DM, DM, NP, 0}; pg8::StaticOrder S; S.init(TG, DM, G, bx);
                pg8::EpiResid E{xsrc + rowoff * DM, a.out + rowoff * DM, DM};
                pg8::gemm_phase<pg8::EpiResid, pg8::StaticOrder, true, true>(lds, gm, S, E);
            }
        } else if (PHO(8) && idx == 15) {
            phase_norm<false>(a.out, a.in[13] + l * DM, hn, TT, nullptr, nullptr, nullptr, lds);
        } else if (PHO(9) && idx == 16) {
            pg8::Gemm gm{hn, (const bf16_t*)(ws + WS_WGU), TT, 2 * FF, DM, DM, 0}; pg8::StaticOrder S; S.init(TT, 2 * FF, G, bx);
            pg8::EpiSwiGLU E{proj, FF};
            for (int rep = 0; rep < (DUP_K == 16 ? 2 : 1); ++rep)
            pg8::gemm_phase<pg8::EpiSwiGLU, pg8::StaticOrder, true, true>(lds, gm, S, E);
        } else if (PHO(10)) {
            pg8::Gemm gm{proj, (const bf16_t*)(ws + WS_WDN), TT, DM, FF, FF, 0}; pg8::StaticOrder S; S.init(TT, DM, G, bx);
            pg8::EpiResid E{a.out, a.out, DM};
            pg8::gemm_phase<pg8::EpiResid, pg8::StaticOrder, true, true>(lds, gm, S, E);
        }
        if (ph + 1 < a.ph_hi) {
            if (!xb_ready) { grid.sync(); xb = xcd_barrier_post(barw, bst); xb_ready = true; }
            else { xcd_barrier(xb); if (DUP_K == 100) { xcd_barrier(xb); xcd_barrier(xb); } }
        }
    }
}

extern "C" void kernel_launch(void* const* d_in, const int* in_sizes, int n_in, void* d_out, int out_size, void* d_ws, size_t ws_size, hipStream_t stream) {
    static int grid = 0;
    if (grid == 0) {
        if (n_in != 16 || out_size != TT * DM || ws_size < WS_END) { fprintf(stderr, "kernel_launch: unexpected shapes / workspace (%d inputs, out %d, ws %zu)\n", n_in, out_size, ws_size); grid = -1; return; }
        int dev = 0, cus = 0, per_cu = 0;
        hipGetDevice(&dev); hipDeviceGetAttribute(&cus, hipDeviceAttributeMultiprocessorCount, dev);
        hipFuncSetAttribute((const void*)fwd_kernel, hipFuncAttributeMaxDynamicSharedMemorySize, LDS_BYTES);
        hipOccupancyMaxActiveBlocksPerMultiprocessor(&per_cu, (const void*)fwd_kernel, NTHR, LDS_BYTES);
        (void)hipGetLastError();
        if (per_cu < 1) per_cu = 1;
        grid = cus * 1;
        if (grid <= 0) grid = 256;
    }
    if (grid < 0) return;
    Args a{};
    for (int i = 0; i < 16; ++i) a.in[i] = (const float*)d_in[i];
    a.out = (float*)d_out; a.ws = (unsigned char*)d_ws; a.ph_lo = 0; a.ph_hi = 36;
    void* args[] = {&a};
    hipError_t e = hipLaunchCooperativeKernel((const void*)fwd_kernel, dim3(grid), dim3(NTHR), args, LDS_BYTES, stream);
    if (e != hipSuccess) fprintf(stderr, "cooperative launch failed: %s (grid %d)\n", hipGetErrorString(e), grid);
}
```

Measured before the change: 5.321 ms.

## Store input projection as per-section planar arrays instead of one wide row

The combined projection buffer changes from row-major with pitch NP=11264 to a planar layout. Each 1024-column section becomes its own contiguous TG×1024 array with pitch 1024. All consumers (mLSTM, pooling, attention, QK-norm, merge and output GEMMs) are updated to the new addressing, which shortens row strides and should improve cache/TLB locality for the per-section accesses. The change also undoes earlier load-issue/finish splitting and register prefetch staging in conv, cvt and gate loads, giving up some latency hiding.

```diff
diff --git a/kernel.hip b/kernel.hip
--- a/kernel.hip
+++ b/kernel.hip
@@ -39,14 +39,15 @@
 
 struct EpiProj {
     static constexpr bool PERM = true, AFTER_DRAIN = false;
-    bf16_t* O; int ldc;
+    bf16_t* O; int ldc; size_t sec_stride;
     __device__ __forceinline__ void operator()(const f32x4 (&acc)[2][2][4][2], const Unit& u, int wr, int wc, int fr, int fq) const {
         const bool sg = (u.pn >= 12 && u.pn < 16) || (u.pn >= 32);
-        const int row0 = u.pm * BM + wr * 64 + fr, col0 = u.pn * BM + wc * 32 + 8 * fq;
+        const int row0 = u.pm * BM + wr * 64 + fr, col0 = (u.pn & 3) * BM + wc * 32 + 8 * fq;
+        bf16_t* const Os = O + (size_t)(u.pn >> 2) * sec_stride;
 #pragma unroll
         for (int ai = 0; ai < 2; ++ai)
 #pragma unroll
-            for (int m = 0; m < 4; ++m) { bf16_t* rowp = O + (size_t)(row0 + ai * HALF + m * 16) * ldc + col0;
+            for (int m = 0; m < 4; ++m) { bf16_t* rowp = Os + (size_t)(row0 + ai * HALF + m * 16) * ldc + col0;
 #pragma unroll
                 for (int bj = 0; bj < 2; ++bj) { f32x4 v0 = acc[ai][bj][m][0], v1 = acc[ai][bj][m][1];
                     if (sg) {
@@ -257,6 +258,8 @@
 constexpr int NBH = GB * 4;
 constexpr int LDS_BYTES = 147456;
 constexpr int NTHR = 512;
+constexpr int PP = 1024;
+#define SEC(C) ((size_t)((C) / 1024) * ((size_t)TG * 1024) + (size_t)((C) % 1024))
 constexpr int C_MQ = 0, C_MK = 1024, C_MV = 2048, C_MO = 3072, C_PU = 4096, C_AQ = 5120, C_AK = 6144, C_AV = 7168, C_GT = 8192;
 constexpr size_t MiB = 1u << 20;
 constexpr size_t WS_ROPE = 1 * MiB;
@@ -377,11 +380,8 @@
 
 
 __device__ __forceinline__ void cvt_item(const float* W, int ldw, int k0, int srccol0, bf16_t* WT, int K, int dstrow0, const float* rowscale, LAS float* scr, int lane) {
-    float wv[32];
-#pragma unroll
-    for (int i = 0; i < 32; ++i) { const int kk = 2 * i + (lane >> 5); wv[i] = W[(size_t)(k0 + kk) * ldw + srccol0 + (lane & 31)]; }
-#pragma unroll
-    for (int i = 0; i < 32; ++i) { const int kk = 2 * i + (lane >> 5); scr[kk * 33 + (lane & 31)] = wv[i]; }
+#pragma unroll 8
+    for (int i = 0; i < 32; ++i) { const int kk = 2 * i + (lane >> 5); scr[kk * 33 + (lane & 31)] = W[(size_t)(k0 + kk) * ldw + srccol0 + (lane & 31)]; }
     LDS_WAIT();
     const int c = lane & 7;
 #pragma unroll
@@ -440,11 +440,7 @@
     LAS float* wif = (LAS float*)lds;
     f32x4 wr[GATES ? 8 : 1][4];
     if (GATES) {
-        float wt[16];
-#pragma unroll
-        for (int i = 0; i < 16; ++i) { const int idx = tid + NTHR * i, k = idx >> 3, e = idx & 7; wt[i] = w_in_l[(size_t)k * NIN + 4096 + e]; }
-#pragma unroll
-        for (int i = 0; i < 16; ++i) { const int idx = tid + NTHR * i, k = idx >> 3, e = idx & 7; wif[e * 1024 + k] = wt[i]; }
+        for (int i = 0; i < 16; ++i) { const int idx = tid + NTHR * i, k = idx >> 3, e = idx & 7; wif[e * 1024 + k] = w_in_l[(size_t)k * NIN + 4096 + e]; }
         __syncthreads();
 #pragma unroll
         for (int e = 0; e < 8; ++e)
@@ -514,14 +510,12 @@
 #pragma unroll
     for (int i = 0; i < 8; ++i) { const int id = tid + NTHR * i, row = id >> 5, cc = id & 31; *(LAS u32x4*)(dst + row * PIT + cc * 16) = pre[i]; }
 }
-__device__ __forceinline__ void load_conv_issue(u32x4 (&rw)[11], const bf16_t* src, int pos0, int tid) {
-    const int cg = tid & 31, r0 = (tid >> 5) * 8;
+__device__ __forceinline__ void load_conv(LAS char* dst, const bf16_t* src, int pos0, const float* cw  , const LAS float* rowscale, float cscale, int tid) {
+    const int cg = tid & 31, rs = tid >> 5, r0 = rs * 8;
+    u32x4 rw[11];
 #pragma unroll
     for (int j = 0; j < 11; ++j) { const int rr = r0 - 3 + j;
-        if (j >= 3 || pos0 + rr >= 0) rw[j] = *(const u32x4*)(src + (ptrdiff_t)rr * NP + cg * 8); else rw[j] = (u32x4){0u, 0u, 0u, 0u}; }
-}
-__device__ __forceinline__ void load_conv_finish(LAS char* dst, const u32x4 (&rw)[11], const float* cw  , const LAS float* rowscale, float cscale, int tid) {
-    const int cg = tid & 31, r0 = (tid >> 5) * 8;
+        if (j >= 3 || pos0 + rr >= 0) rw[j] = *(const u32x4*)(src + (ptrdiff_t)rr * PP + cg * 8); else rw[j] = (u32x4){0u, 0u, 0u, 0u}; }
     float w[4][8];
 #pragma unroll
     for (int j = 0; j < 4; ++j) { const f32x4 a = *(const f32x4*)(cw + j * 2048 + cg * 8), b = *(const f32x4*)(cw + j * 2048 + cg * 8 + 4);
@@ -543,14 +537,11 @@
         *(LAS u32x4*)(dst + (r0 + r) * PIT + cg * 16) = pack8(o);
     }
 }
-__device__ __forceinline__ void load_conv(LAS char* dst, const bf16_t* src, int pos0, const float* cw, const LAS float* rowscale, float cscale, int tid) {
-    u32x4 rw[11]; load_conv_issue(rw, src, pos0, tid); load_conv_finish(dst, rw, cw, rowscale, cscale, tid);
-}
 __device__ __forceinline__ void load_gates(LAS float* vec, const float* gif, int t0, int h, int tid) {
     LAS float* li = vec; LAS float* bc = vec + 128; LAS float* tot = vec + 256;
     const int lane = tid & 63;
     float v = 0.f;
-    if (tid < 128) { const float liv = gif[(size_t)(t0 + tid) * 8 + h]; v = gif[(size_t)(t0 + tid) * 8 + 4 + h]; li[tid] = liv;
+    if (tid < 128) { li[tid] = gif[(size_t)(t0 + tid) * 8 + h]; v = gif[(size_t)(t0 + tid) * 8 + 4 + h];
 #pragma unroll
         for (int o = 1; o < 64; o <<= 1) { const float uu = __shfl_up(v, o); if (lane >= o) v += uu; }
         if (tid == 63) tot[0] = v; }
@@ -571,8 +562,8 @@
     if (tid < 128) es[tid] = __expf(gtot - bc[tid] + li[tid] - ml);
     if (tid == 0) { gch[item] = gtot; mloc[item] = ml; }
     __syncthreads();
-    { u32x4 pv[8]; load_plain_issue(pv, proj + (size_t)t0 * NP + C_MV + h * 256, NP, tid);
-      load_conv(X, proj + (size_t)t0 * NP + C_MK + h * 256, c * 128, convw + 1024 + h * 256, es, 1.0f, tid);
+    { u32x4 pv[8]; load_plain_issue(pv, proj + SEC(C_MV) + (size_t)t0 * PP + h * 256, PP, tid);
+      load_conv(X, proj + SEC(C_MK) + (size_t)t0 * PP + h * 256, c * 128, convw + 1024 + h * 256, es, 1.0f, tid);
       load_plain_commit(Y, pv, tid); }
     __syncthreads();
     { float sn = 0.f; const LAS char* xc = X + ((tid >> 8) * 64) * PIT + (tid & 255) * 2;
@@ -647,14 +638,10 @@
     const int bl = bhl >> 2, h = bhl & 3, item = bhl * 32 + c, t0 = bl * SEQ + c * 128;
     LAS char* X = lds + XOFF; LAS char* Y = lds + YOFF; LAS float* vec = (LAS float*)(lds + VECOFF);
     LAS float* li = vec; LAS float* bc = vec + 128; LAS float* npv = vec + 272;
-    { u32x4 rq[11], rk[11];
-      load_conv_issue(rq, proj + (size_t)t0 * NP + C_MQ + h * 256, c * 128, tid);
-      load_conv_issue(rk, proj + (size_t)t0 * NP + C_MK + h * 256, c * 128, tid);
-      const float npl = (tid < 256) ? nst[(size_t)item * 256 + tid] : 0.f;
-      load_gates(vec, gif, t0, h, tid);
-      if (tid < 256) npv[tid] = npl;
-      load_conv_finish(X, rq, convw + h * 256, nullptr, 0.0625f, tid);
-      load_conv_finish(Y, rk, convw + 1024 + h * 256, nullptr, 1.0f, tid); }
+    load_gates(vec, gif, t0, h, tid);
+    if (tid < 256) npv[tid] = nst[(size_t)item * 256 + tid];
+    load_conv(X, proj + SEC(C_MQ) + (size_t)t0 * PP + h * 256, c * 128, convw + h * 256, nullptr, 0.0625f, tid);
+    load_conv(Y, proj + SEC(C_MK) + (size_t)t0 * PP + h * 256, c * 128, convw + 1024 + h * 256, nullptr, 1.0f, tid);
     __syncthreads();
     const int j0 = 16 * wid, jj = j0 + fr;
     bf16x8 pf[4]; float den, inter, mt;
@@ -705,7 +692,7 @@
         __syncthreads();
         load_plain_commit(Y, pre, tid);
         if (half == 0) load_plain_issue(pre, Cst + (size_t)item * 65536 + 32768, 256, tid);
-        else load_plain_issue(pre, proj + (size_t)t0 * NP + C_MV + h * 256, NP, tid);
+        else load_plain_issue(pre, proj + SEC(C_MV) + (size_t)t0 * PP + h * 256, PP, tid);
         __syncthreads();
 #pragma unroll 1
         for (int t = 0; t < 4; ++t) { const bf16x8 qb = rowfrag_perm(X, PIT, j0, half * 128 + 32 * t, lane);
@@ -732,7 +719,7 @@
 #pragma unroll
         for (int nb = 0; nb < 16; ++nb) acc[nb] = mfma16(vf[nb], pf[t], acc[nb]); }
     const float rdn = 1.0f / fmaxf(fabsf(den), __expf(-mt));
-    bf16_t* op = proj + (size_t)(t0 + jj) * NP + C_MO + h * 256 + 4 * g;
+    bf16_t* op = proj + SEC(C_MO) + (size_t)(t0 + jj) * PP + h * 256 + 4 * g;
     u32x2 sgv[16];
 #pragma unroll
     for (int nb = 0; nb < 16; ++nb) sgv[nb] = *(const u32x2*)(op + 16 * nb);
@@ -749,7 +736,7 @@
     const int grp = lane >> 2, u = lane & 3;
     for (int it = gw; it < TG * 2; it += NGW) {
         const int row = it >> 1, which = it & 1, pos = row & (SEQ - 1);
-        bf16_t* p = proj + (size_t)row * NP + (which ? C_AK : C_AQ) + grp * 64 + 8 * u;
+        bf16_t* p = proj + (which ? SEC(C_AK) : SEC(C_AQ)) + (size_t)row * PP + grp * 64 + 8 * u;
         const u32x4 a = *(const u32x4*)p, b = *(const u32x4*)(p + 32);
         float x1[8], x2[8]; unpack8(a, x1); unpack8(b, x2);
         float ss = 0.f;
@@ -769,17 +756,17 @@
     const int tid = my_tid();
     for (int idx = blockIdx.x * NTHR + tid; idx < (TG / 16) * 128; idx += gridDim.x * NTHR) {
         const int cgi = idx & 127, seg = idx >> 7, r0 = seg * 16, pos0 = r0 & (SEQ - 1), w = 2 << (cgi >> 5);
-        const bf16_t* src = proj + (size_t)r0 * NP + C_PU + cgi * 8;
+        const bf16_t* src = proj + SEC(C_PU) + (size_t)r0 * PP + cgi * 8;
         float sum[8];
 #pragma unroll
         for (int e = 0; e < 8; ++e) sum[e] = 0.f;
-        if (pos0 > 0) for (int j = 1; j < w; ++j) { float f[8]; unpack8(*(const u32x4*)(src - (ptrdiff_t)j * NP), f);
+        if (pos0 > 0) for (int j = 1; j < w; ++j) { float f[8]; unpack8(*(const u32x4*)(src - (ptrdiff_t)j * PP), f);
 #pragma unroll
             for (int e = 0; e < 8; ++e) sum[e] += f[e]; }
         for (int r = 0; r < 16; ++r) {
-            float f[8]; unpack8(*(const u32x4*)(src + (ptrdiff_t)r * NP), f);
+            float f[8]; unpack8(*(const u32x4*)(src + (ptrdiff_t)r * PP), f);
             const int pos = pos0 + r;
-            if (r >= 1 && pos - w >= 0) { float o[8]; unpack8(*(const u32x4*)(src + (ptrdiff_t)(r - w) * NP), o);
+            if (r >= 1 && pos - w >= 0) { float o[8]; unpack8(*(const u32x4*)(src + (ptrdiff_t)(r - w) * PP), o);
 #pragma unroll
                 for (int e = 0; e < 8; ++e) sum[e] -= o[e]; }
             const float rc = 1.0f / (float)(pos + 1 < w ? pos + 1 : w);
@@ -902,7 +889,7 @@
 __device__ __forceinline__ void attn_item(LAS char* lds, bf16_t* proj, int bl, int h, int qb, float lam, float oscale, const float* gdh, float smax) {
     const int tid = my_tid(), lane = tid & 63, wid = __builtin_amdgcn_readfirstlane(tid >> 6), g = lane >> 4, fr = lane & 15;
     const size_t rowbase = (size_t)bl * SEQ; const int q0 = qb * 128, qpos = q0 + 16 * wid + fr;
-    bf16_t* qp = proj + (rowbase + qpos) * NP + C_AQ + h * 128;
+    bf16_t* qp = proj + SEC(C_AQ) + (rowbase + qpos) * PP + h * 128;
     bf16x8 qf[2][2];
 #pragma unroll
     for (int c = 0; c < 2; ++c)
@@ -918,11 +905,11 @@
     const bf16x8 onesf = (bf16x8){one16, one16, one16, one16, one16, one16, one16, one16};
     const int NT = 2 * (qb + 1);
     const int sr0 = tid >> 4, sc = tid & 15;
-    const bf16_t* kg = proj + (rowbase + sr0) * NP + C_AK + h * 128 + sc * 8;
-    const bf16_t* vg = proj + (rowbase + sr0) * NP + C_AV + h * 128 + sc * 8;
+    const bf16_t* kg = proj + SEC(C_AK) + (rowbase + sr0) * PP + h * 128 + sc * 8;
+    const bf16_t* vg = proj + SEC(C_AV) + (rowbase + sr0) * PP + h * 128 + sc * 8;
     const int soff = sr0 * APIT + sc * 16;
     u32x4 kr[2], vr[2];
-#define ATT_LOAD(tile) do { _Pragma("unroll") for (int i = 0; i < 2; ++i) { kr[i] = *(const u32x4*)(kg + (size_t)(64 * (tile) + 32 * i) * NP); vr[i] = *(const u32x4*)(vg + (size_t)(64 * (tile) + 32 * i) * NP); } } while (0)
+#define ATT_LOAD(tile) do { _Pragma("unroll") for (int i = 0; i < 2; ++i) { kr[i] = *(const u32x4*)(kg + (size_t)(64 * (tile) + 32 * i) * PP); vr[i] = *(const u32x4*)(vg + (size_t)(64 * (tile) + 32 * i) * PP); } } while (0)
 #define ATT_STORE(buf) do { LAS char* nb_ = lds + (buf) * ABUF; _Pragma("unroll") for (int i = 0; i < 2; ++i) { *(LAS u32x4*)(nb_ + soff + 32 * i * APIT) = kr[i]; *(LAS u32x4*)(nb_ + ATILE + soff + 32 * i * APIT) = vr[i]; } } while (0)
     ATT_LOAD(0); ATT_STORE(0);
     __syncthreads();
@@ -968,7 +955,7 @@
 #pragma unroll
     for (int nb = 0; nb < 8; ++nb) { const f32x4 gg = ggv[nb];
         u32x2 w; w.x = cvt_pk_bf16(O[0][nb][0] * rstd * gg.x, O[0][nb][1] * rstd * gg.y); w.y = cvt_pk_bf16(O[0][nb][2] * rstd * gg.z, O[0][nb][3] * rstd * gg.w);
-        *(u32x2*)(qp + (C_PU - C_AQ) + 16 * nb + 4 * g) = w; }
+        *(u32x2*)(qp + ((ptrdiff_t)SEC(C_PU) - (ptrdiff_t)SEC(C_AQ)) + 16 * nb + 4 * g) = w; }
 }
 
 #ifndef PH_ONLY
@@ -1016,7 +1003,7 @@
                 phase_norm<true>(xsrc + rowoff * DM, a.in[1] + l * DM, hn, TG, a.in[2] + (size_t)l * DM * NIN, a.in[3] + l * 8, gif, lds);
             } else if (PHO(2) && k == 1) {
                 pg8::Gemm gm{hn, (const bf16_t*)(ws + WS_WIN), TG, NP, DM, DM, 0}; pg8::StaticOrder S; S.init(TG, NP, G, bx);
-                pg8::EpiProj E{proj, NP};
+                pg8::EpiProj E{proj, PP, (size_t)TG * 1024};
                 for (int rep = 0; rep < (DUP_K == 1 ? 2 : 1); ++rep)
                 pg8::gemm_phase<pg8::EpiProj, pg8::StaticOrder, PROJ_ALIGN, true>(lds, gm, S, E);
             } else if (PHO(3) && k == 2) {
@@ -1046,15 +1033,15 @@
 #pragma unroll 1
                 for (int brr = 0; brr < (DUP_K == 5 ? 6 : 3); ++brr) { const int br = brr % 3;
                     pg8::Gemm gm; gm.M = TG; gm.N = DM;
-                    if (br == 0) { gm.A = proj + C_MO; gm.Bt = (const bf16_t*)(ws + WS_WMO); gm.K = DM; gm.lda = NP; gm.a_pn_off = 0; }
+                    if (br == 0) { gm.A = proj + SEC(C_MO); gm.Bt = (const bf16_t*)(ws + WS_WMO); gm.K = DM; gm.lda = PP; gm.a_pn_off = 0; }
                     else if (br == 1) { gm.A = hn; gm.Bt = (const bf16_t*)(ws + WS_WPOOL); gm.K = 256; gm.lda = DM; gm.a_pn_off = 256; }
-                    else { gm.A = proj + C_PU; gm.Bt = (const bf16_t*)(ws + WS_WDIFF); gm.K = DM; gm.lda = NP; gm.a_pn_off = 0; }
+                    else { gm.A = proj + SEC(C_PU); gm.Bt = (const bf16_t*)(ws + WS_WDIFF); gm.K = DM; gm.lda = PP; gm.a_pn_off = 0; }
                     pg8::StaticOrder S; S.init(TG, DM, G, bx);
-                    pg8::EpiMerge E{proj + C_MQ, proj + C_GT + br * DM, NP, br == 0 ? 1 : 0};
+                    pg8::EpiMerge E{proj + SEC(C_MQ), proj + SEC(C_GT) + (size_t)br * ((size_t)TG * 1024), PP, br == 0 ? 1 : 0};
                     pg8::gemm_phase<pg8::EpiMerge, pg8::StaticOrder, true, true>(lds, gm, S, E);
                 }
             } else if (PHO(7)) {
-                pg8::Gemm gm{proj + C_MQ, (const bf16_t*)(ws + WS_WOUT), TG, DM, DM, NP, 0}; pg8::StaticOrder S; S.init(TG, DM, G, bx);
+                pg8::Gemm gm{proj + SEC(C_MQ), (const bf16_t*)(ws + WS_WOUT), TG, DM, DM, PP, 0}; pg8::StaticOrder S; S.init(TG, DM, G, bx);
                 pg8::EpiResid E{xsrc + rowoff * DM, a.out + rowoff * DM, DM};
                 pg8::gemm_phase<pg8::EpiResid, pg8::StaticOrder, true, true>(lds, gm, S, E);
             }
```

After: 5.242 ms. About the same (-1.5%).
